# Kernel tuning notes

Measured on AMD Instinct MI355X. Metric: run time of the kernel, lower is better.

## Reference

```python
"""One inference step of a 4-layer hybrid streaming encoder built from parallel head groups.

Each layer computes h = RMSNorm(x) and applies ONE combined projection of h. Its columns are split among
four head groups that all read the same h:
  (A) multi-scale causal pooling over 4 channel groups with trailing windows 2/4/8/16,
  (B) chunk-band softmax attention: own chunk plus the previous 8 chunks, with a clipped relative-position bias,
  (C) gated DeltaNet with a short causal conv on q/k/v, chunked delta rule, and a gated output norm,
  (D) GLA with a low-rank forget gate, chunked.
The four group outputs are concatenated, passed through ONE output projection, and added to x.
Then x += SqReLU-MLP(RMSNorm(x)). A final RMSNorm is applied at the end.

Inputs
  x_prompt     (BATCH, SEQ, D_MODEL): first SEQ frames of new streams, positions 0..SEQ-1
  x_sample     (DEC_BATCH, DEC_SEQ, D_MODEL): next frames of running streams, positions PAST_LEN..
  cache_pool   (DEPTH, DEC_BATCH, POOL_HIST, W_A): last 15 pooling-group input rows
  cache_attn_k (DEPTH, DEC_BATCH, H_B, L_B, DH_B): newest L_B = min(512, PAST_LEN) keys
  cache_attn_v (DEPTH, DEC_BATCH, H_B, L_B, DH_B): matching values
  state_conv   (DEPTH, DEC_BATCH, CONV_W-1, 3*W_C): DeltaNet short-conv buffer (pre-conv q/k/v)
  state_delta  (DEPTH, DEC_BATCH, H_C, DK_C, DV_C): gated DeltaNet state
  state_gla    (DEPTH, DEC_BATCH, H_D, DK_D, DV_D): GLA state
  Per-layer weights are stacked on a leading DEPTH axis; final_norm_g has shape (D_MODEL,).

Output tuple
  y_prompt (BATCH, SEQ, D_MODEL), y_sample (DEC_BATCH, DEC_SEQ, D_MODEL),
  prompt group:
    pool_p (DEPTH, BATCH, 15, W_A)
    k_p, v_p (DEPTH, BATCH, H_B, min(512, SEQ), DH_B)
    conv_p (DEPTH, BATCH, 3, 3*W_C)
    delta_p (DEPTH, BATCH, H_C, DK_C, DV_C)
    gla_p (DEPTH, BATCH, H_D, DK_D, DV_D)
  sample group:
    pool_s (DEPTH, DEC_BATCH, 15, W_A)
    k_s, v_s new rows (DEPTH, DEC_BATCH, H_B, DEC_SEQ, DH_B)
    conv_s (DEPTH, DEC_BATCH, 3, 3*W_C)
    delta_s (DEPTH, DEC_BATCH, H_C, DK_C, DV_C)
    gla_s (DEPTH, DEC_BATCH, H_D, DK_D, DV_D)
"""
import math
import jax
import jax.numpy as jnp
from jax import lax

D_MODEL = 1024
BATCH = 8
SEQ = 2048
DEPTH = 4
DEC_BATCH = 32
DEC_SEQ = 32
PAST_LEN = 2048

CHUNK = 64
W_A = D_MODEL // 4
W_B = D_MODEL // 4
W_C = D_MODEL // 4
W_D = D_MODEL // 4
MIX_WIDTH = W_A + W_B + W_C + W_D
POOL_WINDOWS = (2, 4, 8, 16)
N_POOL = 4
POOL_GW = W_A // N_POOL
POOL_HIST = 15
H_B = 4
DH_B = W_B // H_B
BAND_CHUNKS = 8
ATTN_WINDOW = BAND_CHUNKS * CHUNK
REL_CLIP = 256
H_C = 4
DK_C = W_C // H_C
DV_C = W_C // H_C
CONV_W = 4
QKV_C = 3 * W_C
H_D = 4
DK_D = W_D // (2 * H_D)
DV_D = W_D // H_D
WK_D = H_D * DK_D
GLA_RANK = 16
GLA_GATE_NORM = 16.0
D_FF = 4 * D_MODEL
EPS = 1e-6
NEG_INF = -1e30
PROJ_SIZES = (W_A, 3 * W_B, QKV_C, W_C, H_C, H_C, WK_D, WK_D, W_D, W_D, GLA_RANK)
IN_COLS = W_A + 3 * W_B + QKV_C + W_C + 2 * H_C + 2 * WK_D + 2 * W_D + GLA_RANK


def _rmsnorm(x, g):
    xf = x.astype(jnp.float32)
    y = xf * lax.rsqrt(jnp.mean(xf * xf, axis=-1, keepdims=True) + EPS)
    return (y * g.astype(jnp.float32)).astype(x.dtype)


def _l2norm(x):
    return x * lax.rsqrt(jnp.sum(x * x, axis=-1, keepdims=True) + EPS)


def _split_cols(p):
    parts, off = [], 0
    for n in PROJ_SIZES:
        parts.append(p[..., off:off + n])
        off += n
    return parts


def _rel_bias(table, rel):
    idx = jnp.clip(rel, -REL_CLIP, REL_CLIP) + REL_CLIP
    return table.astype(jnp.float32)[:, idx]


def _to_chunks(t, cs):
    b, n = t.shape[0], t.shape[1] // cs
    t = t.reshape((b, n, cs) + t.shape[2:])
    return jnp.transpose(t, (1, 0, 3, 2) + tuple(range(4, t.ndim)))


def _from_chunks(t):
    n, b, h, cs = t.shape[:4]
    t = jnp.transpose(t, (1, 0, 3, 2) + tuple(range(4, t.ndim)))
    return t.reshape((b, n * cs, h) + t.shape[4:])


def _pool_mixer(u, hist, pos0, w_pool, scale):
    b, t = u.shape[:2]
    ext = jnp.concatenate([hist.astype(u.dtype), u], axis=1)
    ef = ext.astype(jnp.float32)
    c0 = jnp.concatenate([jnp.zeros((b, 1, W_A), jnp.float32), jnp.cumsum(ef, axis=1)], axis=1)
    pos = pos0 + jnp.arange(t)
    groups = []
    for gi, win in enumerate(POOL_WINDOWS):
        lo, hi = gi * POOL_GW, (gi + 1) * POOL_GW
        wsum = (c0[:, POOL_HIST + 1:POOL_HIST + 1 + t, lo:hi]
                - c0[:, POOL_HIST + 1 - win:POOL_HIST + 1 - win + t, lo:hi])
        cnt = jnp.minimum(win, pos + 1).astype(jnp.float32)[None, :, None]
        groups.append(wsum / cnt - ef[:, POOL_HIST:, lo:hi])
    pooled = jnp.stack(groups, axis=2)
    y = jnp.einsum('btgc,gcd->btgd', pooled, w_pool.astype(jnp.float32)).reshape(b, t, W_A)
    return (y * scale.astype(jnp.float32)).astype(u.dtype), ext[:, -POOL_HIST:]


def _band_attention_prompt(q, k, v, table):
    b, t = q.shape[:2]
    nc = t // CHUNK
    nb = BAND_CHUNKS + 1
    qc, kc, vc = (a.astype(jnp.float32).reshape(b, nc, CHUNK, H_B, DH_B) for a in (q, k, v))
    pad = ((0, 0), (BAND_CHUNKS, 0), (0, 0), (0, 0), (0, 0))
    kp, vp = jnp.pad(kc, pad), jnp.pad(vc, pad)
    kband = jnp.concatenate([kp[:, j:j + nc] for j in range(nb)], axis=2)
    vband = jnp.concatenate([vp[:, j:j + nc] for j in range(nb)], axis=2)
    qi = jnp.arange(CHUNK)
    kj = jnp.arange(nb * CHUNK)
    bias = _rel_bias(table, kj[None, :] - BAND_CHUNKS * CHUNK - qi[:, None])
    kpos = (jnp.arange(nc)[:, None] - BAND_CHUNKS) * CHUNK + kj[None, :]
    s = jnp.einsum('bnqhd,bnkhd->bnhqk', qc, kband) * (DH_B ** -0.5) + bias[None, None]
    s = jnp.where((kpos >= 0)[None, :, None, None, :], s, NEG_INF)
    p = jax.nn.softmax(s, axis=-1)
    o = jnp.einsum('bnhqk,bnkhd->bnqhd', p, vband)
    return o.reshape(b, t, W_B).astype(q.dtype)


def _attention_sample(q, k, v, k_cache, v_cache, table):
    b, t = q.shape[:2]
    n_cache = k_cache.shape[2]
    kall = jnp.concatenate([k_cache.astype(jnp.float32), jnp.transpose(k, (0, 2, 1, 3)).astype(jnp.float32)], axis=2)
    vall = jnp.concatenate([v_cache.astype(jnp.float32), jnp.transpose(v, (0, 2, 1, 3)).astype(jnp.float32)], axis=2)
    bias = _rel_bias(table, jnp.arange(n_cache + t)[None, :] - n_cache - jnp.arange(t)[:, None])
    s = jnp.einsum('bqhd,bhkd->bhqk', q.astype(jnp.float32), kall) * (DH_B ** -0.5) + bias[None]
    p = jax.nn.softmax(s, axis=-1)
    o = jnp.einsum('bhqk,bhkd->bqhd', p, vall)
    return o.reshape(b, t, W_B).astype(q.dtype)


def _gated_delta_chunked(q, k, v, g, beta, s0):
    t = q.shape[1]
    cs = min(CHUNK, t)
    xs = tuple(_to_chunks(a, cs) for a in (q, k, v, g, beta))
    incl = jnp.tril(jnp.ones((cs, cs), dtype=bool))
    strict = jnp.tril(jnp.ones((cs, cs), dtype=bool), -1)
    eye = jnp.eye(cs, dtype=jnp.float32)

    def step(S, inp):
        qc, kc, vc, gc, bc = inp
        dv = vc.shape[-1]
        G = jnp.cumsum(gc, axis=-1)
        diff = G[..., :, None] - G[..., None, :]
        dec = jnp.where(incl, jnp.exp(jnp.where(incl, diff, 0.0)), 0.0)
        A = jnp.where(strict, bc[..., :, None] * jnp.einsum('bhid,bhjd->bhij', kc, kc) * dec, 0.0)
        rhs = jnp.concatenate([bc[..., None] * vc, (bc * jnp.exp(G))[..., None] * kc], axis=-1)
        sol = lax.linalg.triangular_solve(A + eye, rhs, left_side=True, lower=True, unit_diagonal=True)
        u, w = sol[..., :dv], sol[..., dv:]
        un = u - jnp.einsum('bhik,bhkv->bhiv', w, S)
        qk = jnp.einsum('bhik,bhjk->bhij', qc, kc) * dec
        o = (jnp.einsum('bhik,bhkv->bhiv', qc * jnp.exp(G)[..., None], S)
             + jnp.einsum('bhij,bhjv->bhiv', qk, un))
        gl = G[..., -1:]
        S = (jnp.exp(gl)[..., None] * S
             + jnp.einsum('bhjk,bhjv->bhkv', kc * jnp.exp(gl - G)[..., None], un))
        return S, o

    s_fin, o = lax.scan(step, s0, xs)
    return _from_chunks(o), s_fin


def _gla_chunked(q, k, v, gk, s0):
    t = q.shape[1]
    cs = min(CHUNK, t)
    xs = tuple(_to_chunks(a, cs) for a in (q, k, v, gk))
    incl = jnp.tril(jnp.ones((cs, cs), dtype=bool))[:, :, None]

    def step(S, inp):
        qc, kc, vc, gc = inp
        G = jnp.cumsum(gc, axis=2)
        diff = G[:, :, :, None, :] - G[:, :, None, :, :]
        dec = jnp.where(incl, jnp.exp(jnp.where(incl, diff, 0.0)), 0.0)
        att = jnp.einsum('bhik,bhjk,bhijk->bhij', qc, kc, dec)
        o = (jnp.einsum('bhik,bhkv->bhiv', qc * jnp.exp(G), S)
             + jnp.einsum('bhij,bhjv->bhiv', att, vc))
        gl = G[:, :, -1:, :]
        S = (jnp.exp(gl[:, :, 0, :])[..., None] * S
             + jnp.einsum('bhjk,bhjv->bhkv', kc * jnp.exp(gl - G), vc))
        return S, o

    s_fin, o = lax.scan(step, s0, xs)
    return _from_chunks(o), s_fin


def _delta_mixer(qkv, z, a, bb, conv_hist, s0, conv_w, a_log, dt_bias, norm_g):
    b, t = qkv.shape[:2]
    ext = jnp.concatenate([conv_hist.astype(qkv.dtype), qkv], axis=1)
    acc = ext[:, 0:t] * conv_w[0]
    for j in range(1, CONV_W):
        acc = acc + ext[:, j:j + t] * conv_w[j]
    c = jax.nn.silu(acc.astype(jnp.float32))
    q = _l2norm(c[..., :W_C].reshape(b, t, H_C, DK_C)) * (DK_C ** -0.5)
    k = _l2norm(c[..., W_C:2 * W_C].reshape(b, t, H_C, DK_C))
    v = c[..., 2 * W_C:].reshape(b, t, H_C, DV_C)
    beta = jax.nn.sigmoid(bb.astype(jnp.float32))
    g = -jnp.exp(a_log.astype(jnp.float32)) * jax.nn.softplus(a.astype(jnp.float32) + dt_bias.astype(jnp.float32))
    o, s_new = _gated_delta_chunked(q, k, v, g, beta, s0.astype(jnp.float32))
    o = _rmsnorm(o, norm_g) * jax.nn.silu(z.astype(jnp.float32).reshape(b, t, H_C, DV_C))
    return o.reshape(b, t, W_C).astype(qkv.dtype), ext[:, -(CONV_W - 1):], s_new


def _gla_mixer(q, k, v, gate, gk_low, s0, w_gk, b_gk, norm_g):
    b, t = q.shape[:2]
    gk = jax.nn.log_sigmoid(jnp.einsum('btr,rk->btk', gk_low.astype(jnp.float32), w_gk.astype(jnp.float32))
                            + b_gk.astype(jnp.float32)) / GLA_GATE_NORM
    qh = q.astype(jnp.float32).reshape(b, t, H_D, DK_D) * (DK_D ** -0.5)
    kh = k.astype(jnp.float32).reshape(b, t, H_D, DK_D)
    vh = v.astype(jnp.float32).reshape(b, t, H_D, DV_D)
    o, s_new = _gla_chunked(qh, kh, vh, gk.reshape(b, t, H_D, DK_D), s0.astype(jnp.float32))
    o = _rmsnorm(o, norm_g) * jax.nn.silu(gate.astype(jnp.float32).reshape(b, t, H_D, DV_D))
    return o.reshape(b, t, W_D).astype(q.dtype), s_new


def _trunk(x, pos0, pool_h, kv_h, conv_h, sd_h, sg_h, w):
    (attn_norm_g, w_in, pool_w, pool_scale, rel_bias, conv_w, a_log, dt_bias, delta_norm_g,
     gla_w_gk, gla_b_gk, gla_norm_g, w_out, mlp_norm_g, w_up, w_down, final_norm_g) = w
    b, t = x.shape[:2]
    new_pool, new_k, new_v, new_conv, new_sd, new_sg = [], [], [], [], [], []
    for l in range(DEPTH):
        h = _rmsnorm(x, attn_norm_g[l])
        (u_a, qkv_b, qkv_c, z_c, a_c, b_c, q_d, k_d, v_d, g_d, gk_d) = _split_cols(
            jnp.einsum('btd,dc->btc', h, w_in[l]))
        y_a, st_pool = _pool_mixer(u_a, pool_h[l], pos0, pool_w[l], pool_scale[l])
        q_b, k_b, v_b = (qkv_b[..., i * W_B:(i + 1) * W_B].reshape(b, t, H_B, DH_B) for i in range(3))
        if kv_h is None:
            y_b = _band_attention_prompt(q_b, k_b, v_b, rel_bias[l])
            keep = min(ATTN_WINDOW, t)
            k_rows, v_rows = k_b[:, t - keep:], v_b[:, t - keep:]
        else:
            y_b = _attention_sample(q_b, k_b, v_b, kv_h[0][l], kv_h[1][l], rel_bias[l])
            k_rows, v_rows = k_b, v_b
        y_c, st_conv, st_d = _delta_mixer(qkv_c, z_c, a_c, b_c, conv_h[l], sd_h[l], conv_w[l],
                                          a_log[l], dt_bias[l], delta_norm_g[l])
        y_d, st_g = _gla_mixer(q_d, k_d, v_d, g_d, gk_d, sg_h[l], gla_w_gk[l], gla_b_gk[l], gla_norm_g[l])
        mix = jnp.concatenate([y_a, y_b, y_c, y_d], axis=-1)
        x = x + jnp.einsum('btc,cd->btd', mix, w_out[l])
        h2 = _rmsnorm(x, mlp_norm_g[l])
        up = jnp.square(jax.nn.relu(jnp.einsum('btd,df->btf', h2, w_up[l])))
        x = x + jnp.einsum('btf,fd->btd', up, w_down[l])
        new_pool.append(st_pool.astype(x.dtype))
        new_k.append(jnp.transpose(k_rows, (0, 2, 1, 3)))
        new_v.append(jnp.transpose(v_rows, (0, 2, 1, 3)))
        new_conv.append(st_conv.astype(x.dtype))
        new_sd.append(st_d.astype(x.dtype))
        new_sg.append(st_g.astype(x.dtype))
    y = _rmsnorm(x, final_norm_g)
    return (y, jnp.stack(new_pool), jnp.stack(new_k), jnp.stack(new_v),
            jnp.stack(new_conv), jnp.stack(new_sd), jnp.stack(new_sg))


def setup_inputs(seed: int = 0) -> dict:
    key = jax.random.key(seed)
    ks = jax.random.split(key, 32)
    f32 = jnp.float32

    def nrm(i, shape, scale):
        return scale * jax.random.normal(ks[i], shape, f32)

    l_b = min(ATTN_WINDOW, PAST_LEN)
    dt = jnp.exp(jax.random.uniform(ks[20], (DEPTH, H_C), f32, math.log(1e-3), math.log(1e-1)))
    return {
        'x_prompt': nrm(0, (BATCH, SEQ, D_MODEL), 1.0),
        'x_sample': nrm(1, (DEC_BATCH, DEC_SEQ, D_MODEL), 1.0),
        'cache_pool': nrm(2, (DEPTH, DEC_BATCH, POOL_HIST, W_A), 1.0),
        'cache_attn_k': nrm(3, (DEPTH, DEC_BATCH, H_B, l_b, DH_B), 1.0),
        'cache_attn_v': nrm(4, (DEPTH, DEC_BATCH, H_B, l_b, DH_B), 1.0),
        'state_conv': nrm(5, (DEPTH, DEC_BATCH, CONV_W - 1, QKV_C), 1.0),
        'state_delta': nrm(6, (DEPTH, DEC_BATCH, H_C, DK_C, DV_C), DK_C ** -0.5),
        'state_gla': nrm(7, (DEPTH, DEC_BATCH, H_D, DK_D, DV_D), 1.0),
        'attn_norm_g': 1.0 + nrm(8, (DEPTH, D_MODEL), 0.05),
        'w_in': nrm(9, (DEPTH, D_MODEL, IN_COLS), D_MODEL ** -0.5),
        'pool_w': nrm(10, (DEPTH, N_POOL, POOL_GW, POOL_GW), POOL_GW ** -0.5),
        'pool_scale': 1.0 + nrm(11, (DEPTH, W_A), 0.1),
        'rel_bias': nrm(12, (DEPTH, H_B, 2 * REL_CLIP + 1), 0.5),
        'conv_w': nrm(13, (DEPTH, CONV_W, QKV_C), CONV_W ** -0.5),
        'a_log': jnp.log(jax.random.uniform(ks[14], (DEPTH, H_C), f32, 1.0, 16.0)),
        'dt_bias': dt + jnp.log(-jnp.expm1(-dt)),
        'delta_norm_g': 1.0 + nrm(15, (DEPTH, DV_C), 0.05),
        'gla_w_gk': nrm(16, (DEPTH, GLA_RANK, WK_D), GLA_RANK ** -0.5),
        'gla_b_gk': nrm(17, (DEPTH, WK_D), 0.1),
        'gla_norm_g': 1.0 + nrm(18, (DEPTH, DV_D), 0.05),
        'w_out': nrm(19, (DEPTH, MIX_WIDTH, D_MODEL), MIX_WIDTH ** -0.5),
        'mlp_norm_g': 1.0 + nrm(21, (DEPTH, D_MODEL), 0.05),
        'w_up': nrm(22, (DEPTH, D_MODEL, D_FF), D_MODEL ** -0.5),
        'w_down': nrm(23, (DEPTH, D_FF, D_MODEL), 0.5 * D_FF ** -0.5),
        'final_norm_g': 1.0 + nrm(24, (D_MODEL,), 0.05),
    }


def reference(x_prompt, x_sample, cache_pool, cache_attn_k, cache_attn_v, state_conv, state_delta,
              state_gla, attn_norm_g, w_in, pool_w, pool_scale, rel_bias, conv_w, a_log, dt_bias,
              delta_norm_g, gla_w_gk, gla_b_gk, gla_norm_g, w_out, mlp_norm_g, w_up, w_down,
              final_norm_g):
    w = (attn_norm_g, w_in, pool_w, pool_scale, rel_bias, conv_w, a_log, dt_bias, delta_norm_g,
         gla_w_gk, gla_b_gk, gla_norm_g, w_out, mlp_norm_g, w_up, w_down, final_norm_g)
    bp = x_prompt.shape[0]
    dtp = x_prompt.dtype
    y_prompt, pool_p, k_p, v_p, conv_p, delta_p, gla_p = _trunk(
        x_prompt, 0,
        jnp.zeros((DEPTH, bp, POOL_HIST, W_A), dtp), None,
        jnp.zeros((DEPTH, bp, CONV_W - 1, QKV_C), dtp),
        jnp.zeros((DEPTH, bp, H_C, DK_C, DV_C), dtp),
        jnp.zeros((DEPTH, bp, H_D, DK_D, DV_D), dtp), w)
    y_sample, pool_s, k_s, v_s, conv_s, delta_s, gla_s = _trunk(
        x_sample, PAST_LEN, cache_pool, (cache_attn_k, cache_attn_v), state_conv,
        state_delta, state_gla, w)
    return (y_prompt, y_sample, pool_p, k_p, v_p, conv_p, delta_p, gla_p,
            pool_s, k_s, v_s, conv_s, delta_s, gla_s)
```

## Files before the change

### kernel.hip

```cpp
#include <hip/hip_runtime.h>
#include <hip/hip_cooperative_groups.h>
#include <cstdio>
#include <cstdint>
namespace cg = cooperative_groups;

#ifndef ONE_LAUNCH
#define ONE_LAUNCH 1
#endif

typedef unsigned short bf16_t;
typedef short bf16x8 __attribute__((ext_vector_type(8)));
typedef float f32x4 __attribute__((ext_vector_type(4)));
typedef unsigned u32x4 __attribute__((ext_vector_type(4)));

constexpr int DM = 1024, NTOK = 17408, NPROMPT = 16384, PC = 2944, INC = 2840, DFF = 4096, DEPTH = 4;
constexpr int C_UA = 0, C_QB = 256, C_KB = 512, C_VB = 768, C_QC = 1024, C_ZC = 1792, C_AC = 2048, C_BC = 2052,
              C_QD = 2056, C_KD = 2184, C_VD = 2312, C_GD = 2568, C_GK = 2824;
constexpr int NITEM = 1152;
constexpr float EPSV = 1e-6f;
constexpr int LDS_BYTES = 77824;

constexpr size_t WB_IN = 0, WB_OUT = (size_t)PC * DM, WB_UP = WB_OUT + (size_t)DM * DM, WB_DN = WB_UP + (size_t)DFF * DM,
                 WB_ELEMS = WB_DN + (size_t)DM * DFF;
constexpr size_t OFF_WB0 = 0, OFF_WB1 = WB_ELEMS * 2, OFF_XRES = OFF_WB1 + WB_ELEMS * 2, OFF_XB = OFF_XRES + (size_t)NTOK * DM * 4,
                 OFF_SSQ = OFF_XB + (size_t)NTOK * DM * 2, OFF_REG = OFF_SSQ + (size_t)16 * NTOK * 4;
constexpr size_t R_P = 0, R_MIX = R_P + (size_t)NTOK * PC * 2, R_DM = R_MIX + (size_t)NTOK * DM * 2, R_DN = R_DM + (size_t)NITEM * 16384,
                 R_DR = R_DN + (size_t)NITEM * 16384, R_DO0 = R_DR + (size_t)NITEM * 8192, R_DS = R_DO0 + (size_t)NITEM * 8192,
                 R_GN = R_DS + (size_t)NITEM * 16384, R_GQ = R_GN + (size_t)NITEM * 8192, R_GO0 = R_GQ + (size_t)NITEM * 4096,
                 R_GD = R_GO0 + (size_t)NITEM * 8192, R_GS = R_GD + (size_t)NITEM * 128, R_END = R_GS + (size_t)NITEM * 8192;
constexpr size_t OFF_BAR = OFF_REG + R_END;
constexpr size_t WS_NEED = OFF_BAR + 16384;
static_assert((size_t)NTOK * DFF * 2 <= R_END, "up overlay");
constexpr size_t O_YP = 0, O_YS = 16777216, O_POOLP = O_YS + 1048576, O_KP = O_POOLP + 122880, O_VP = O_KP + 4194304, O_CONVP = O_VP + 4194304,
                 O_DELTAP = O_CONVP + 73728, O_GLAP = O_DELTAP + 524288, O_POOLS = O_GLAP + 262144, O_KS = O_POOLS + 491520, O_VS = O_KS + 1048576,
                 O_CONVS = O_VS + 1048576, O_DELTAS = O_CONVS + 294912, O_GLAS = O_DELTAS + 2097152;

struct Params {
    const float *x_prompt, *x_sample, *cache_pool, *cache_k, *cache_v, *state_conv, *state_delta, *state_gla;
    const float *attn_norm_g, *w_in, *pool_w, *pool_scale, *rel_bias, *conv_w, *a_log, *dt_bias, *delta_norm_g, *gla_w_gk, *gla_b_gk,
        *gla_norm_g, *w_out, *mlp_norm_g, *w_up, *w_down, *final_norm_g;
    float* out;
    char* ws;
    unsigned* bar;
    int ph_begin, ph_end, use_cg, pad0;
};

__device__ __forceinline__ float bf2f(bf16_t v) { return __uint_as_float(((unsigned)v) << 16); }
__device__ __forceinline__ bf16_t f2bf(float f) { unsigned u = __float_as_uint(f); u += 0x7fffu + ((u >> 16) & 1u); return (bf16_t)(u >> 16); }
__device__ __forceinline__ unsigned pack2(float lo, float hi) { return (unsigned)f2bf(lo) | ((unsigned)f2bf(hi) << 16); }
__device__ __forceinline__ float ldf(const float* p) { return *p; }
__device__ __forceinline__ float ldf(const bf16_t* p) { return bf2f(*p); }
__device__ __forceinline__ float wave_sum(float v) {
#pragma unroll
    for (int o = 32; o; o >>= 1) v += __shfl_xor(v, o);
    return v;
}
__device__ __forceinline__ float siluf(float x) { return x / (1.f + expf(-x)); }

template <typename TA, typename TB>
__device__ __forceinline__ f32x4 mm16(const TA* A, int a_rs, int a_cs, const TB* B, int b_rs, int b_cs, int K, f32x4 acc, int lane) {
    const int i = lane & 15, kq = lane >> 4;
    const TA* ap = A + i * a_rs + kq * a_cs;
    const TB* bp = B + kq * b_rs + i * b_cs;
    for (int k0 = 0; k0 < K; k0 += 32) {
        float a[8], b[8];
#pragma unroll
        for (int u = 0; u < 8; ++u) { a[u] = ldf(ap + (k0 + 4 * u) * a_cs); b[u] = ldf(bp + (k0 + 4 * u) * b_rs); }
#pragma unroll
        for (int u = 0; u < 8; ++u) acc = __builtin_amdgcn_mfma_f32_16x16x4f32(a[u], b[u], acc, 0, 0, 0);
    }
    return acc;
}
template <typename TA, typename TB>
__device__ __forceinline__ f32x4 mm16s(const TA* A, int a_rs, int a_cs, const TB* B, int b_rs, int b_cs, int K, f32x4 acc, int lane) {
    const int i = lane & 15, kq = lane >> 4;
    const TA* ap = A + i * a_rs + kq * a_cs;
    const TB* bp = B + kq * b_rs + i * b_cs;
    for (int k0 = 0; k0 < K; k0 += 16) {
        float a[4], b[4];
#pragma unroll
        for (int u = 0; u < 4; ++u) { a[u] = ldf(ap + (k0 + 4 * u) * a_cs); b[u] = ldf(bp + (k0 + 4 * u) * b_rs); }
#pragma unroll
        for (int u = 0; u < 4; ++u) acc = __builtin_amdgcn_mfma_f32_16x16x4f32(a[u], b[u], acc, 0, 0, 0);
    }
    return acc;
}

__device__ __forceinline__ int tid_opaque() { int t = threadIdx.x; asm volatile("" : "+v"(t)); return t; }
__device__ __forceinline__ const float* xin_row(const Params& p, int row) {
    return row < NPROMPT ? p.x_prompt + (size_t)row * DM : p.x_sample + (size_t)(row - NPROMPT) * DM;
}

__device__ void convert_tile(const float* __restrict__ src, bf16_t* __restrict__ dst, int K, int N, const float* __restrict__ g, int tile, char* lds) {
    float* T = (float*)lds;
    const int nkt = K >> 6, kt = tile % nkt, nt = tile / nkt, t = tid_opaque();
    __syncthreads();
#pragma unroll
    for (int i = 0; i < 4; ++i) {
        const int kl = (t >> 4) + 16 * i, k = kt * 64 + kl, nl = (t & 15) * 4, n0 = nt * 64 + nl;
        float4 v = make_float4(0.f, 0.f, 0.f, 0.f);
        if (n0 < N) v = *(const float4*)(src + (size_t)k * N + n0);
        if (g) { const float s = g[k]; v.x *= s; v.y *= s; v.z *= s; v.w *= s; }
        T[(nl + 0) * 65 + kl] = v.x; T[(nl + 1) * 65 + kl] = v.y; T[(nl + 2) * 65 + kl] = v.z; T[(nl + 3) * 65 + kl] = v.w;
    }
    __syncthreads();
    const int n = t >> 2, kc = (t & 3) * 16;
    const float* r = T + n * 65 + kc;
    uint4 a, b;
    a.x = pack2(r[0], r[1]); a.y = pack2(r[2], r[3]); a.z = pack2(r[4], r[5]); a.w = pack2(r[6], r[7]);
    b.x = pack2(r[8], r[9]); b.y = pack2(r[10], r[11]); b.z = pack2(r[12], r[13]); b.w = pack2(r[14], r[15]);
    bf16_t* d = dst + (size_t)(nt * 64 + n) * K + kt * 64 + kc;
    *(uint4*)d = a; *(uint4*)(d + 8) = b;
}
constexpr int CV_IN = 16 * 46, CV_OUT = 16 * 16, CV_UP = 16 * 64, CV_DN = 64 * 16, CV_TOTAL = CV_IN + CV_OUT + CV_UP + CV_DN;
__device__ void convert_layer_item(const Params& p, int l, int it, char* lds) {
    bf16_t* wb = (bf16_t*)(p.ws + ((l & 1) ? OFF_WB1 : OFF_WB0));
    if (it < CV_IN) convert_tile(p.w_in + (size_t)l * DM * INC, wb + WB_IN, DM, INC, p.attn_norm_g + l * DM, it, lds);
    else if ((it -= CV_IN) < CV_OUT) convert_tile(p.w_out + (size_t)l * DM * DM, wb + WB_OUT, DM, DM, nullptr, it, lds);
    else if ((it -= CV_OUT) < CV_UP) convert_tile(p.w_up + (size_t)l * DM * DFF, wb + WB_UP, DM, DFF, p.mlp_norm_g + l * DM, it, lds);
    else { it -= CV_UP; convert_tile(p.w_down + (size_t)l * DFF * DM, wb + WB_DN, DFF, DM, nullptr, it, lds); }
}

__device__ void prologue_rows(const Params& p, int it) {
    const int w = tid_opaque() >> 6, lane = tid_opaque() & 63, row = it * 4 + w;
    const float* x = xin_row(p, row);
    float* xres = (float*)(p.ws + OFF_XRES) + (size_t)row * DM;
    bf16_t* xb = (bf16_t*)(p.ws + OFF_XB) + (size_t)row * DM;
    float* ssq = (float*)(p.ws + OFF_SSQ);
    float s = 0.f;
#pragma unroll
    for (int i = 0; i < 4; ++i) {
        const int c = lane * 4 + 256 * i;
        float4 v = *(const float4*)(x + c);
        s += v.x * v.x + v.y * v.y + v.z * v.z + v.w * v.w;
        *(float4*)(xres + c) = v;
        uint2 o; o.x = pack2(v.x, v.y); o.y = pack2(v.z, v.w);
        *(uint2*)(xb + c) = o;
    }
    s = wave_sum(s);
    if (lane < 16) ssq[(size_t)row * 16 + lane] = lane == 0 ? s : 0.f;
}

struct EpiP { bf16_t* obf; int ldo; float* xres; bf16_t* xb; const float* ssq_in; float* ssq_out; };
constexpr int GLD = 64;
template <int EPI>
__device__ void gemm_tile(const bf16_t* __restrict__ A, int lda, const bf16_t* __restrict__ Bt, int K, int tm, int tn, const EpiP& e, char* lds) {
    const int t = tid_opaque(), lane = t & 63, w = t >> 6, wm = w >> 1, wn = w & 1, fr = lane & 15, fq = lane >> 4;
    const int lr = t >> 3, lc = (t & 7) * 8, lcs = ((t & 7) ^ ((lr >> 1) & 7)) * 8, rsw = fr >> 1;
    const bf16_t* ag = A + (size_t)(tm * 128 + lr) * lda + lc;
    const bf16_t* bg = Bt + (size_t)(tn * 128 + lr) * K + lc;
    f32x4 acc[4][4];
#pragma unroll
    for (int i = 0; i < 4; ++i)
#pragma unroll
        for (int j = 0; j < 4; ++j) acc[i][j] = (f32x4){0.f, 0.f, 0.f, 0.f};
    u32x4 ra[4], rb[4];
#pragma unroll
    for (int i = 0; i < 4; ++i) { ra[i] = *(const u32x4*)(ag + (size_t)(32 * i) * lda); rb[i] = *(const u32x4*)(bg + (size_t)(32 * i) * K); }
    __syncthreads();
    {
        bf16_t* As = (bf16_t*)lds; bf16_t* Bs = As + 128 * GLD;
#pragma unroll
        for (int i = 0; i < 4; ++i) { *(u32x4*)(As + (lr + 32 * i) * GLD + lcs) = ra[i]; *(u32x4*)(Bs + (lr + 32 * i) * GLD + lcs) = rb[i]; }
    }
    __syncthreads();
    const int nk = K >> 6;
    for (int kt = 0; kt < nk; ++kt) {
        const bf16_t* As = (const bf16_t*)(lds + (kt & 1) * (256 * GLD * 2)); const bf16_t* Bs = As + 128 * GLD;
        if (kt + 1 < nk) {
#pragma unroll
            for (int i = 0; i < 4; ++i) { ra[i] = *(const u32x4*)(ag + (size_t)(32 * i) * lda + (kt + 1) * 64); rb[i] = *(const u32x4*)(bg + (size_t)(32 * i) * K + (kt + 1) * 64); }
        }
#pragma unroll
        for (int kh = 0; kh < 2; ++kh) {
            bf16x8 af[4], bfr[4];
#pragma unroll
            for (int i = 0; i < 4; ++i) {
                af[i] = *(const bf16x8*)(As + (wm * 64 + i * 16 + fr) * GLD + (((kh * 4 + fq) ^ rsw) * 8));
                bfr[i] = *(const bf16x8*)(Bs + (wn * 64 + i * 16 + fr) * GLD + (((kh * 4 + fq) ^ rsw) * 8));
            }
#pragma unroll
            for (int i = 0; i < 4; ++i)
#pragma unroll
                for (int j = 0; j < 4; ++j) acc[i][j] = __builtin_amdgcn_mfma_f32_16x16x32_bf16(bfr[j], af[i], acc[i][j], 0, 0, 0);
        }
        if (kt + 1 < nk) {
            bf16_t* An = (bf16_t*)(lds + ((kt + 1) & 1) * (256 * GLD * 2)); bf16_t* Bn = An + 128 * GLD;
#pragma unroll
            for (int i = 0; i < 4; ++i) { *(u32x4*)(An + (lr + 32 * i) * GLD + lcs) = ra[i]; *(u32x4*)(Bn + (lr + 32 * i) * GLD + lcs) = rb[i]; }
        }
        __syncthreads();
    }
#pragma unroll
    for (int i = 0; i < 4; ++i) {
        const int row = tm * 128 + wm * 64 + i * 16 + fr;
        float rs = 1.f;
        if (EPI == 0 || EPI == 2) {
            const f32x4* pp = (const f32x4*)(e.ssq_in + (size_t)row * 16);
            const f32x4 a = (pp[0] + pp[1]) + (pp[2] + pp[3]);
            rs = rsqrtf(((a[0] + a[1]) + (a[2] + a[3])) * (1.f / DM) + EPSV);
        }
        float sq = 0.f;
#pragma unroll
        for (int j = 0; j < 4; ++j) {
            const int col = tn * 128 + wn * 64 + j * 16 + fq * 4;
            f32x4 v = acc[i][j];
            if (EPI == 0) {
                uint2 o; o.x = pack2(v[0] * rs, v[1] * rs); o.y = pack2(v[2] * rs, v[3] * rs);
                *(uint2*)(e.obf + (size_t)row * e.ldo + col) = o;
            } else if (EPI == 2) {
                float a0 = fmaxf(v[0] * rs, 0.f), a1 = fmaxf(v[1] * rs, 0.f), a2 = fmaxf(v[2] * rs, 0.f), a3 = fmaxf(v[3] * rs, 0.f);
                uint2 o; o.x = pack2(a0 * a0, a1 * a1); o.y = pack2(a2 * a2, a3 * a3);
                *(uint2*)(e.obf + (size_t)row * e.ldo + col) = o;
            } else {
                float4 x = *(const float4*)(e.xres + (size_t)row * DM + col);
                x.x += v[0]; x.y += v[1]; x.z += v[2]; x.w += v[3];
                *(float4*)(e.xres + (size_t)row * DM + col) = x;
                uint2 o; o.x = pack2(x.x, x.y); o.y = pack2(x.z, x.w);
                *(uint2*)(e.xb + (size_t)row * DM + col) = o;
                sq += x.x * x.x + x.y * x.y + x.z * x.z + x.w * x.w;
            }
        }
        if (EPI == 1) {
            sq += __shfl_xor(sq, 16); sq += __shfl_xor(sq, 32);
            if (fq == 0) e.ssq_out[(size_t)row * 16 + tn * 2 + wn] = sq;
        }
    }
}

struct Item { int b, h, c, cs, row0; bool sample; };
__device__ __forceinline__ Item decode_item(int item) {
    Item r;
    if (item < 1024) { r.b = item >> 7; r.h = (item >> 5) & 3; r.c = item & 31; r.cs = 64; r.row0 = r.b * 2048 + r.c * 64; r.sample = false; }
    else { const int s = item - 1024; r.b = s >> 2; r.h = s & 3; r.c = 0; r.cs = 32; r.row0 = NPROMPT + r.b * 32; r.sample = true; }
    return r;
}

__device__ void delta_prep(const Params& p, int l, int item, char* lds) {
    const Item it = decode_item(item);
    const int cs = it.cs, h = it.h, t = tid_opaque(), lane = t & 63, w = t >> 6, fr = lane & 15, fq = lane >> 4;
    float* Ks = (float*)lds;
    float* X = (float*)(lds + 16640);
    float* Am = (float*)(lds + 49664);
    bf16_t* QKm = (bf16_t*)(lds + 66304);
    float* Gs = (float*)(lds + 74752);
    float* Bs = (float*)(lds + 75008);
    const bf16_t* P = (const bf16_t*)(p.ws + OFF_REG + R_P);
    const float* cw = p.conv_w + (size_t)l * 4 * 768;
    const float* hist = p.state_conv + (size_t)(l * 32 + it.b) * 3 * 768;
    bf16_t* Raw = (bf16_t*)(lds + 49664);
    __syncthreads();
    for (int e = t; e < (cs + 3) * 24; e += 256) {
        const int r = e / 24, ci = e - r * 24, which = ci >> 3, d0 = (ci & 7) * 8, tt = r - 3, cwi = which * 256 + h * 64 + d0;
        u32x4 v = (u32x4){0u, 0u, 0u, 0u};
        if (tt >= 0 || (!it.sample && it.c > 0)) v = *(const u32x4*)(P + (size_t)(it.row0 + tt) * PC + C_QC + cwi);
        else if (it.sample) {
            const float4 a = *(const float4*)(hist + (3 + tt) * 768 + cwi), b = *(const float4*)(hist + (3 + tt) * 768 + cwi + 4);
            v[0] = pack2(a.x, a.y); v[1] = pack2(a.z, a.w); v[2] = pack2(b.x, b.y); v[3] = pack2(b.z, b.w);
        }
        *(u32x4*)(Raw + r * 192 + ci * 8) = v;
    }
    __syncthreads();
    for (int e = t; e < cs * 192; e += 256) {
        const int tok = e / 192, ch = e - tok * 192, which = ch >> 6, d = ch & 63, cwi = which * 256 + h * 64 + d;
        float acc = 0.f;
#pragma unroll
        for (int j = 0; j < 4; ++j) acc += bf2f(Raw[(tok + j) * 192 + ch]) * cw[j * 768 + cwi];
        const float cv = siluf(acc);
        if (which == 0) X[tok * 129 + 64 + d] = cv; else if (which == 1) Ks[tok * 65 + d] = cv; else X[tok * 129 + d] = cv;
    }
    __syncthreads();
    for (int tok = w; tok < cs; tok += 4) {
        const float kv = Ks[tok * 65 + lane], qv = X[tok * 129 + 64 + lane];
        const float sk = wave_sum(kv * kv), sq = wave_sum(qv * qv);
        Ks[tok * 65 + lane] = kv * rsqrtf(sk + EPSV);
        X[tok * 129 + 64 + lane] = qv * rsqrtf(sq + EPSV) * 0.125f;
    }
    if (t < cs) {
        const float a = bf2f(P[(size_t)(it.row0 + t) * PC + C_AC + h]), bb = bf2f(P[(size_t)(it.row0 + t) * PC + C_BC + h]);
        const float xs = a + p.dt_bias[l * 4 + h];
        const float sp = xs > 20.f ? xs : log1pf(expf(xs));
        Gs[t] = -expf(p.a_log[l * 4 + h]) * sp;
        Bs[t] = 1.f / (1.f + expf(-bb));
    }
    __syncthreads();
    if (w == 0) {
        float v = lane < cs ? Gs[lane] : 0.f;
#pragma unroll
        for (int o = 1; o < 64; o <<= 1) { const float n = __shfl_up(v, o); if (lane >= o) v += n; }
        if (lane < cs) Gs[lane] = v;
    }
    __syncthreads();
    const bool act = (w * 16 < cs);
    f32x4 qreg[4];
    if (act) {
        f32x4 aK[4], aQ[4];
#pragma unroll
        for (int jt = 0; jt < 4; ++jt) {
            aK[jt] = (f32x4){0.f, 0.f, 0.f, 0.f}; aQ[jt] = aK[jt];
            if (jt * 16 < cs) {
                aK[jt] = mm16(Ks + w * 16 * 65, 65, 1, Ks + jt * 16 * 65, 1, 65, 64, aK[jt], lane);
                aQ[jt] = mm16(X + w * 16 * 129 + 64, 129, 1, Ks + jt * 16 * 65, 1, 65, 64, aQ[jt], lane);
            }
        }
#pragma unroll
        for (int nt = 0; nt < 4; ++nt)
#pragma unroll
            for (int r = 0; r < 4; ++r) { const int i = w * 16 + fq * 4 + r; qreg[nt][r] = X[i * 129 + 64 + nt * 16 + fr] * expf(Gs[i]); }
#pragma unroll
        for (int jt = 0; jt < 4; ++jt)
            if (jt * 16 < cs) {
#pragma unroll
                for (int r = 0; r < 4; ++r) {
                    const int i = w * 16 + fq * 4 + r, j = jt * 16 + fr;
                    const float dec = (j <= i) ? expf(Gs[i] - Gs[j]) : 0.f;
                    Am[i * 65 + j] = (j < i) ? Bs[i] * aK[jt][r] * dec : 0.f;
                    QKm[i * 66 + j] = f2bf(aQ[jt][r] * dec);
                }
            }
    }
    __syncthreads();
    for (int e = t; e < cs * 64; e += 256) {
        const int i = e >> 6, d = e & 63;
        const float b = Bs[i];
        X[i * 129 + 64 + d] = b * expf(Gs[i]) * Ks[i * 65 + d];
        X[i * 129 + d] *= b;
    }
    __syncthreads();
    for (int r0 = 0; r0 < cs; r0 += 16) {
        if (r0 > 0) {
#pragma unroll
            for (int q2 = 0; q2 < 2; ++q2) {
                const int ct = w * 2 + q2;
                f32x4 z = (f32x4){0.f, 0.f, 0.f, 0.f};
                const f32x4 c = mm16s(Am + r0 * 65, 65, 1, X + ct * 16, 129, 1, r0, z, lane);
#pragma unroll
                for (int r = 0; r < 4; ++r) X[(r0 + fq * 4 + r) * 129 + ct * 16 + fr] -= c[r];
            }
            __syncthreads();
        }
        if (t < 128) {
            float x[16];
#pragma unroll
            for (int i = 0; i < 16; ++i) x[i] = X[(r0 + i) * 129 + t];
#pragma unroll
            for (int i = 1; i < 16; ++i) {
                const float* ar = Am + (r0 + i) * 65 + r0;
#pragma unroll
                for (int j = 0; j < i; ++j) x[i] -= ar[j] * x[j];
            }
#pragma unroll
            for (int i = 1; i < 16; ++i) X[(r0 + i) * 129 + t] = x[i];
        }
        __syncthreads();
    }
    const float gl = Gs[cs - 1];
    for (int e = t; e < cs * 64; e += 256) { const int i = e >> 6, d = e & 63; Ks[i * 65 + d] *= expf(gl - Gs[i]); }
    __syncthreads();
    float* oM = (float*)(p.ws + OFF_REG + R_DM) + (size_t)item * 4096;
    float* oN = (float*)(p.ws + OFF_REG + R_DN) + (size_t)item * 4096;
    bf16_t* oR = (bf16_t*)(p.ws + OFF_REG + R_DR) + (size_t)item * 4096;
    bf16_t* oO = (bf16_t*)(p.ws + OFF_REG + R_DO0) + (size_t)item * 4096;
    const float egl = expf(gl);
#pragma unroll
    for (int bt = 0; bt < 4; ++bt) {
        f32x4 z = (f32x4){0.f, 0.f, 0.f, 0.f};
        f32x4 cm = mm16(Ks + w * 16, 1, 65, X + 64 + bt * 16, 129, 1, cs, z, lane);
        f32x4 cn = mm16(Ks + w * 16, 1, 65, X + bt * 16, 129, 1, cs, z, lane);
#pragma unroll
        for (int r = 0; r < 4; ++r) {
            const int a = w * 16 + fq * 4 + r, b = bt * 16 + fr;
            oM[a * 64 + b] = ((a == b) ? egl : 0.f) - cm[r];
            oN[a * 64 + b] = cn[r];
        }
    }
    if (act) {
#pragma unroll
        for (int bt = 0; bt < 4; ++bt) {
            f32x4 z = (f32x4){0.f, 0.f, 0.f, 0.f};
            f32x4 cr = mm16(QKm + w * 16 * 66, 66, 1, X + 64 + bt * 16, 129, 1, cs, z, lane);
            f32x4 co = mm16(QKm + w * 16 * 66, 66, 1, X + bt * 16, 129, 1, cs, z, lane);
#pragma unroll
            for (int r = 0; r < 4; ++r) {
                const int i = w * 16 + fq * 4 + r, b = bt * 16 + fr;
                oR[i * 64 + b] = f2bf(qreg[bt][r] - cr[r]);
                oO[i * 64 + b] = f2bf(co[r]);
            }
        }
    }
}

__device__ void gla_prep(const Params& p, int l, int item, char* lds) {
    const Item it = decode_item(item);
    const int cs = it.cs, h = it.h, t = tid_opaque(), lane = t & 63, w = t >> 6, fr = lane & 15, fq = lane >> 4;
    float* Qg = (float*)lds;
    float* Kn = (float*)(lds + 8448);
    float* Kd = (float*)(lds + 16896);
    float* Gs = (float*)(lds + 25344);
    float* Vs = (float*)(lds + 33792);
    float* Att = (float*)(lds + 50432);
    const bf16_t* P = (const bf16_t*)(p.ws + OFF_REG + R_P);
    float* GL = (float*)(lds + 67072);
    float* WG = (float*)(lds + 71424);
    float* Tot = (float*)(lds + 73472);
    __syncthreads();
    for (int e = t; e < cs * 16; e += 256) GL[(e >> 4) * 17 + (e & 15)] = bf2f(P[(size_t)(it.row0 + (e >> 4)) * PC + C_GK + (e & 15)]);
    for (int e = t; e < 512; e += 256) WG[e] = p.gla_w_gk[(size_t)(l * 16 + (e >> 5)) * 128 + h * 32 + (e & 31)];
    __syncthreads();
    for (int e = t; e < cs * 32; e += 256) {
        const int tok = e >> 5, kk = e & 31;
        const bf16_t* pr = P + (size_t)(it.row0 + tok) * PC;
        Qg[tok * 33 + kk] = bf2f(pr[C_QD + h * 32 + kk]);
        Kn[tok * 33 + kk] = bf2f(pr[C_KD + h * 32 + kk]);
        float x = p.gla_b_gk[l * 128 + h * 32 + kk];
#pragma unroll
        for (int r = 0; r < 16; ++r) x += GL[tok * 17 + r] * WG[r * 32 + kk];
        const float ls = fminf(x, 0.f) - log1pf(expf(-fabsf(x)));
        Gs[tok * 33 + kk] = ls * (1.f / 16.f);
    }
    for (int e = t; e < cs * 64; e += 256) {
        const int tok = e >> 6, d = e & 63;
        Vs[tok * 65 + d] = bf2f(P[(size_t)(it.row0 + tok) * PC + C_VD + h * 64 + d]);
    }
    __syncthreads();
    {
        const int kk = t & 31, part = t >> 5, n = cs >> 3;
        float loc = 0.f;
        for (int i = 0; i < n; ++i) loc += Gs[(part * n + i) * 33 + kk];
        Tot[part * 32 + kk] = loc;
        __syncthreads();
        float base = 0.f;
        for (int pp = 0; pp < part; ++pp) base += Tot[pp * 32 + kk];
        for (int i = 0; i < n; ++i) { base += Gs[(part * n + i) * 33 + kk]; Gs[(part * n + i) * 33 + kk] = base; }
    }
    __syncthreads();
    bf16_t* oQ = (bf16_t*)(p.ws + OFF_REG + R_GQ) + (size_t)item * 2048;
    for (int e = t; e < cs * 32; e += 256) {
        const int tok = e >> 5, kk = e & 31;
        const float G = Gs[tok * 33 + kk], gl = Gs[(cs - 1) * 33 + kk], q = Qg[tok * 33 + kk], k = Kn[tok * 33 + kk];
        const float qg = q * 0.17677669529663687f * expf(G);
        Qg[tok * 33 + kk] = qg; Kn[tok * 33 + kk] = k * expf(-G); Kd[tok * 33 + kk] = k * expf(gl - G);
        oQ[tok * 32 + kk] = f2bf(qg);
    }
    if (t < 32) ((float*)(p.ws + OFF_REG + R_GD))[(size_t)item * 32 + t] = expf(Gs[(cs - 1) * 33 + t]);
    __syncthreads();
    const bool act = (w * 16 < cs);
    if (act) {
#pragma unroll
        for (int jt = 0; jt < 4; ++jt)
            if (jt * 16 < cs) {
                f32x4 z = (f32x4){0.f, 0.f, 0.f, 0.f};
                f32x4 a = mm16(Qg + w * 16 * 33, 33, 1, Kn + jt * 16 * 33, 1, 33, 32, z, lane);
#pragma unroll
                for (int r = 0; r < 4; ++r) { const int i = w * 16 + fq * 4 + r, j = jt * 16 + fr; Att[i * 65 + j] = (j <= i) ? a[r] : 0.f; }
            }
    }
    float* oN = (float*)(p.ws + OFF_REG + R_GN) + (size_t)item * 2048;
#pragma unroll
    for (int q2 = 0; q2 < 2; ++q2) {
        const int tile = w + 4 * q2, at = tile >> 2, vt = tile & 3;
        f32x4 z = (f32x4){0.f, 0.f, 0.f, 0.f};
        f32x4 cn = mm16(Kd + at * 16, 1, 33, Vs + vt * 16, 65, 1, cs, z, lane);
#pragma unroll
        for (int r = 0; r < 4; ++r) oN[(at * 16 + fq * 4 + r) * 64 + vt * 16 + fr] = cn[r];
    }
    __syncthreads();
    if (act) {
        bf16_t* oO = (bf16_t*)(p.ws + OFF_REG + R_GO0) + (size_t)item * 4096;
#pragma unroll
        for (int vt = 0; vt < 4; ++vt) {
            f32x4 z = (f32x4){0.f, 0.f, 0.f, 0.f};
            f32x4 co = mm16(Att + w * 16 * 65, 65, 1, Vs + vt * 16, 65, 1, cs, z, lane);
#pragma unroll
            for (int r = 0; r < 4; ++r) oO[(w * 16 + fq * 4 + r) * 64 + vt * 16 + fr] = f2bf(co[r]);
        }
    }
}

__device__ void delta_scan(const Params& p, int l, int idx, char* lds) {
    const int t = tid_opaque(), lane = t & 63, w = t >> 6, fr = lane & 15, fq = lane >> 4;
    float* Sl = (float*)lds;
    int item0, nsteps, v0; float* outp; const float* s0 = nullptr;
    if (idx < 128) { const int bh = idx >> 2; v0 = (idx & 3) * 16; item0 = bh * 32; nsteps = 32; outp = p.out + O_DELTAP + ((size_t)l * 32 + bh) * 4096; }
    else { const int s = idx - 128, bh = s >> 2; v0 = (s & 3) * 16; item0 = 1024 + bh; nsteps = 1; outp = p.out + O_DELTAS + ((size_t)l * 128 + bh) * 4096;
           s0 = p.state_delta + ((size_t)l * 128 + bh) * 4096; }
    const float* gM = (const float*)(p.ws + OFF_REG + R_DM);
    const float* gN = (const float*)(p.ws + OFF_REG + R_DN);
    float* gS = (float*)(p.ws + OFF_REG + R_DS);
    f32x4 sreg;
#pragma unroll
    for (int r = 0; r < 4; ++r) sreg[r] = s0 ? s0[(w * 16 + fq * 4 + r) * 64 + v0 + fr] : 0.f;
    __syncthreads();
#pragma unroll
    for (int r = 0; r < 4; ++r) Sl[(w * 16 + fq * 4 + r) * 17 + fr] = sreg[r];
    __syncthreads();
    for (int c = 0; c < nsteps; ++c) {
        const size_t ib = (size_t)(item0 + c) * 4096;
        float aM[16];
#pragma unroll
        for (int kk = 0; kk < 16; ++kk) aM[kk] = gM[ib + (w * 16 + fr) * 64 + kk * 4 + fq];
        f32x4 acc;
#pragma unroll
        for (int r = 0; r < 4; ++r) { const int a = w * 16 + fq * 4 + r; acc[r] = gN[ib + a * 64 + v0 + fr]; gS[ib + a * 64 + v0 + fr] = sreg[r]; }
#pragma unroll
        for (int kk = 0; kk < 16; ++kk) acc = __builtin_amdgcn_mfma_f32_16x16x4f32(aM[kk], Sl[(kk * 4 + fq) * 17 + fr], acc, 0, 0, 0);
        __syncthreads();
        sreg = acc;
#pragma unroll
        for (int r = 0; r < 4; ++r) Sl[(w * 16 + fq * 4 + r) * 17 + fr] = sreg[r];
        __syncthreads();
    }
#pragma unroll
    for (int r = 0; r < 4; ++r) outp[(w * 16 + fq * 4 + r) * 64 + v0 + fr] = sreg[r];
}

__device__ void gla_scan(const Params& p, int l, int idx) {
    const int t = tid_opaque();
    int item0, nsteps, e; float* outp; float S = 0.f;
    if (idx < 256) { const int bh = idx >> 3; e = (idx & 7) * 256 + t; item0 = bh * 32; nsteps = 32; outp = p.out + O_GLAP + ((size_t)l * 32 + bh) * 2048; }
    else { const int s = idx - 256, bh = s >> 3; e = (s & 7) * 256 + t; item0 = 1024 + bh; nsteps = 1; outp = p.out + O_GLAS + ((size_t)l * 128 + bh) * 2048;
           S = p.state_gla[((size_t)l * 128 + bh) * 2048 + e]; }
    const float* gN = (const float*)(p.ws + OFF_REG + R_GN);
    const float* gD = (const float*)(p.ws + OFF_REG + R_GD);
    float* gS = (float*)(p.ws + OFF_REG + R_GS);
    const int a = e >> 6;
    for (int c = 0; c < nsteps; ++c) {
        const size_t ib = (size_t)(item0 + c);
        gS[ib * 2048 + e] = S;
        S = gD[ib * 32 + a] * S + gN[ib * 2048 + e];
    }
    outp[e] = S;
}

__device__ void attn_item(const Params& p, int l, int item, char* lds) {
    bf16_t* Ks = (bf16_t*)lds;
    bf16_t* Vt = (bf16_t*)(lds + 9216);
    float* bias = (float*)(lds + 18432);
    const bf16_t* P = (const bf16_t*)(p.ws + OFF_REG + R_P);
    bf16_t* mix = (bf16_t*)(p.ws + OFF_REG + R_MIX);
    const int t = tid_opaque(), lane = t & 63, w = t >> 6, fr = lane & 15, fq = lane >> 4;
    int b, h, c = 0, nq, qrow0, nkb, kb0 = 0; bool sample;
    if (item < 1024) { b = item >> 7; c = (item >> 2) & 31; h = item & 3; nq = 64; qrow0 = b * 2048 + c * 64; kb0 = c > 8 ? c - 8 : 0; nkb = c - kb0 + 1; sample = false; }
    else { const int s = item - 1024; b = s >> 2; h = s & 3; nq = 32; qrow0 = NPROMPT + b * 32; nkb = 9; sample = true; }
    __syncthreads();
    for (int i = t; i < 513; i += 256) bias[i] = p.rel_bias[(size_t)(l * 4 + h) * 513 + i];
    const bool act = (w * 16 < nq);
    bf16x8 qf0 = {0, 0, 0, 0, 0, 0, 0, 0}, qf1 = qf0;
    if (act) { const bf16_t* qp = P + (size_t)(qrow0 + w * 16 + fr) * PC + C_QB + h * 64 + fq * 8; qf0 = *(const bf16x8*)qp; qf1 = *(const bf16x8*)(qp + 32); }
    float m = -1e30f, lsum = 0.f;
    f32x4 o[4];
#pragma unroll
    for (int i = 0; i < 4; ++i) o[i] = (f32x4){0.f, 0.f, 0.f, 0.f};
    const int qi = w * 16 + fr;
    const int key = t >> 2, dc = (t & 3) * 16;
    for (int kb = 0; kb < nkb; ++kb) {
        int nvalid = 64, relbase;
        uint4 k0, k1, v0, v1;
        if (!sample) {
            relbase = (kb0 + kb - c) * 64;
            const bf16_t* kp = P + (size_t)(b * 2048 + (kb0 + kb) * 64 + key) * PC + C_KB + h * 64 + dc;
            k0 = *(const uint4*)kp; k1 = *(const uint4*)(kp + 8); v0 = *(const uint4*)(kp + 256); v1 = *(const uint4*)(kp + 264);
        } else if (kb < 8) {
            relbase = kb * 64 - 512;
            const size_t off = ((((size_t)l * 32 + b) * 4 + h) * 512 + kb * 64 + key) * 64 + dc;
            const float4* kp = (const float4*)(p.cache_k + off); const float4* vp = (const float4*)(p.cache_v + off);
            float4 a = kp[0], bb = kp[1], cc = kp[2], dd = kp[3];
            k0.x = pack2(a.x, a.y); k0.y = pack2(a.z, a.w); k0.z = pack2(bb.x, bb.y); k0.w = pack2(bb.z, bb.w);
            k1.x = pack2(cc.x, cc.y); k1.y = pack2(cc.z, cc.w); k1.z = pack2(dd.x, dd.y); k1.w = pack2(dd.z, dd.w);
            a = vp[0]; bb = vp[1]; cc = vp[2]; dd = vp[3];
            v0.x = pack2(a.x, a.y); v0.y = pack2(a.z, a.w); v0.z = pack2(bb.x, bb.y); v0.w = pack2(bb.z, bb.w);
            v1.x = pack2(cc.x, cc.y); v1.y = pack2(cc.z, cc.w); v1.z = pack2(dd.x, dd.y); v1.w = pack2(dd.z, dd.w);
        } else {
            relbase = 0; nvalid = 32;
            k0 = make_uint4(0, 0, 0, 0); k1 = k0; v0 = k0; v1 = k0;
            if (key < 32) {
                const bf16_t* kp = P + (size_t)(NPROMPT + b * 32 + key) * PC + C_KB + h * 64 + dc;
                k0 = *(const uint4*)kp; k1 = *(const uint4*)(kp + 8); v0 = *(const uint4*)(kp + 256); v1 = *(const uint4*)(kp + 264);
            }
        }
        __syncthreads();
        *(uint4*)(Ks + key * 72 + dc) = k0; *(uint4*)(Ks + key * 72 + dc + 8) = k1;
        {
            const unsigned vv[8] = {v0.x, v0.y, v0.z, v0.w, v1.x, v1.y, v1.z, v1.w};
#pragma unroll
            for (int j = 0; j < 8; ++j) { Vt[(dc + 2 * j) * 72 + key] = (bf16_t)(vv[j] & 0xffffu); Vt[(dc + 2 * j + 1) * 72 + key] = (bf16_t)(vv[j] >> 16); }
        }
        __syncthreads();
        if (act) {
            f32x4 s[4];
#pragma unroll
            for (int tt = 0; tt < 4; ++tt) {
                const bf16_t* kr = Ks + (tt * 16 + fr) * 72 + fq * 8;
                f32x4 z = (f32x4){0.f, 0.f, 0.f, 0.f};
                z = __builtin_amdgcn_mfma_f32_16x16x32_bf16(*(const bf16x8*)kr, qf0, z, 0, 0, 0);
                z = __builtin_amdgcn_mfma_f32_16x16x32_bf16(*(const bf16x8*)(kr + 32), qf1, z, 0, 0, 0);
                s[tt] = z;
            }
            float mb = -1e30f;
#pragma unroll
            for (int tt = 0; tt < 4; ++tt)
#pragma unroll
                for (int r = 0; r < 4; ++r) {
                    const int kj = tt * 16 + fq * 4 + r;
                    int rel = relbase + kj - qi; rel = rel < -256 ? -256 : (rel > 256 ? 256 : rel);
                    float sc = s[tt][r] * 0.125f + bias[rel + 256];
                    sc = (kj < nvalid) ? sc : -1e30f;
                    s[tt][r] = sc; mb = fmaxf(mb, sc);
                }
            mb = fmaxf(mb, __shfl_xor(mb, 16)); mb = fmaxf(mb, __shfl_xor(mb, 32));
            const float mn = fmaxf(m, mb), alpha = __expf(m - mn);
            m = mn;
            float ps = 0.f;
#pragma unroll
            for (int tt = 0; tt < 4; ++tt)
#pragma unroll
                for (int r = 0; r < 4; ++r) { const float pv = __expf(s[tt][r] - mn); s[tt][r] = pv; ps += pv; }
            lsum = lsum * alpha + ps;
#pragma unroll
            for (int dt = 0; dt < 4; ++dt) o[dt] *= alpha;
#pragma unroll
            for (int u = 0; u < 2; ++u) {
                union { bf16x8 v; unsigned q[4]; } pf;
                pf.q[0] = pack2(s[2 * u][0], s[2 * u][1]); pf.q[1] = pack2(s[2 * u][2], s[2 * u][3]);
                pf.q[2] = pack2(s[2 * u + 1][0], s[2 * u + 1][1]); pf.q[3] = pack2(s[2 * u + 1][2], s[2 * u + 1][3]);
#pragma unroll
                for (int dt = 0; dt < 4; ++dt) {
                    const bf16_t* vr = Vt + (dt * 16 + fr) * 72 + u * 32 + fq * 4;
                    union { bf16x8 v; uint2 q[2]; } vf;
                    vf.q[0] = *(const uint2*)vr; vf.q[1] = *(const uint2*)(vr + 16);
                    o[dt] = __builtin_amdgcn_mfma_f32_16x16x32_bf16(vf.v, pf.v, o[dt], 0, 0, 0);
                }
            }
        }
    }
    if (act) {
        lsum += __shfl_xor(lsum, 16); lsum += __shfl_xor(lsum, 32);
        const float inv = 1.f / lsum;
        bf16_t* op = mix + (size_t)(qrow0 + qi) * DM + 256 + h * 64 + fq * 4;
#pragma unroll
        for (int dt = 0; dt < 4; ++dt) { uint2 ov; ov.x = pack2(o[dt][0] * inv, o[dt][1] * inv); ov.y = pack2(o[dt][2] * inv, o[dt][3] * inv); *(uint2*)(op + dt * 16) = ov; }
    }
}

__device__ void delta_out(const Params& p, int l, int item, char* lds) {
    const Item it = decode_item(item);
    const int cs = it.cs, h = it.h, t = tid_opaque(), lane = t & 63, w = t >> 6, fr = lane & 15, fq = lane >> 4;
    bf16_t* Rl = (bf16_t*)lds;
    float* Sl = (float*)(lds + 8448);
    const bf16_t* gR = (const bf16_t*)(p.ws + OFF_REG + R_DR) + (size_t)item * 4096;
    const bf16_t* gO = (const bf16_t*)(p.ws + OFF_REG + R_DO0) + (size_t)item * 4096;
    const float* gS = (const float*)(p.ws + OFF_REG + R_DS) + (size_t)item * 4096;
    const bf16_t* P = (const bf16_t*)(p.ws + OFF_REG + R_P);
    bf16_t* mix = (bf16_t*)(p.ws + OFF_REG + R_MIX);
    __syncthreads();
    for (int e = t; e < cs * 64; e += 256) Rl[(e >> 6) * 66 + (e & 63)] = gR[e];
    for (int e = t; e < 4096; e += 256) Sl[(e >> 6) * 65 + (e & 63)] = gS[e];
    __syncthreads();
    if (w * 16 < cs) {
        f32x4 acc[4]; float ss[4] = {0.f, 0.f, 0.f, 0.f};
#pragma unroll
        for (int vt = 0; vt < 4; ++vt) {
#pragma unroll
            for (int r = 0; r < 4; ++r) acc[vt][r] = bf2f(gO[(w * 16 + fq * 4 + r) * 64 + vt * 16 + fr]);
            acc[vt] = mm16(Rl + w * 16 * 66, 66, 1, Sl + vt * 16, 65, 1, 64, acc[vt], lane);
#pragma unroll
            for (int r = 0; r < 4; ++r) ss[r] += acc[vt][r] * acc[vt][r];
        }
#pragma unroll
        for (int r = 0; r < 4; ++r) {
            float s = ss[r];
            s += __shfl_xor(s, 1); s += __shfl_xor(s, 2); s += __shfl_xor(s, 4); s += __shfl_xor(s, 8);
            const float rs = rsqrtf(s * (1.f / 64.f) + EPSV);
            const int row = it.row0 + w * 16 + fq * 4 + r;
#pragma unroll
            for (int vt = 0; vt < 4; ++vt) {
                const int v = vt * 16 + fr;
                const float z = bf2f(P[(size_t)row * PC + C_ZC + h * 64 + v]);
                mix[(size_t)row * DM + 512 + h * 64 + v] = f2bf(acc[vt][r] * rs * p.delta_norm_g[l * 64 + v] * siluf(z));
            }
        }
    }
}
__device__ void gla_out(const Params& p, int l, int item, char* lds) {
    const Item it = decode_item(item);
    const int cs = it.cs, h = it.h, t = tid_opaque(), lane = t & 63, w = t >> 6, fr = lane & 15, fq = lane >> 4;
    bf16_t* Ql = (bf16_t*)lds;
    float* Sl = (float*)(lds + 4352);
    const bf16_t* gQ = (const bf16_t*)(p.ws + OFF_REG + R_GQ) + (size_t)item * 2048;
    const bf16_t* gO = (const bf16_t*)(p.ws + OFF_REG + R_GO0) + (size_t)item * 4096;
    const float* gS = (const float*)(p.ws + OFF_REG + R_GS) + (size_t)item * 2048;
    const bf16_t* P = (const bf16_t*)(p.ws + OFF_REG + R_P);
    bf16_t* mix = (bf16_t*)(p.ws + OFF_REG + R_MIX);
    __syncthreads();
    for (int e = t; e < cs * 32; e += 256) Ql[(e >> 5) * 34 + (e & 31)] = gQ[e];
    for (int e = t; e < 2048; e += 256) Sl[(e >> 6) * 65 + (e & 63)] = gS[e];
    __syncthreads();
    if (w * 16 < cs) {
        f32x4 acc[4]; float ss[4] = {0.f, 0.f, 0.f, 0.f};
#pragma unroll
        for (int vt = 0; vt < 4; ++vt) {
#pragma unroll
            for (int r = 0; r < 4; ++r) acc[vt][r] = bf2f(gO[(w * 16 + fq * 4 + r) * 64 + vt * 16 + fr]);
            acc[vt] = mm16(Ql + w * 16 * 34, 34, 1, Sl + vt * 16, 65, 1, 32, acc[vt], lane);
#pragma unroll
            for (int r = 0; r < 4; ++r) ss[r] += acc[vt][r] * acc[vt][r];
        }
#pragma unroll
        for (int r = 0; r < 4; ++r) {
            float s = ss[r];
            s += __shfl_xor(s, 1); s += __shfl_xor(s, 2); s += __shfl_xor(s, 4); s += __shfl_xor(s, 8);
            const float rs = rsqrtf(s * (1.f / 64.f) + EPSV);
            const int row = it.row0 + w * 16 + fq * 4 + r;
#pragma unroll
            for (int vt = 0; vt < 4; ++vt) {
                const int v = vt * 16 + fr;
                const float z = bf2f(P[(size_t)row * PC + C_GD + h * 64 + v]);
                mix[(size_t)row * DM + 768 + h * 64 + v] = f2bf(acc[vt][r] * rs * p.gla_norm_g[l * 64 + v] * siluf(z));
            }
        }
    }
}

__device__ void pool_item(const Params& p, int l, int item, char* lds) {
    const int tile = item >> 2, g = item & 3, win = 2 << g;
    const int t = tid_opaque(), lane = t & 63, w = t >> 6, fr = lane & 15, fq = lane >> 4;
    float* Wl = (float*)lds;
    float* U = (float*)(lds + 16640);
    float* Pl = (float*)(lds + 28672);
    const bf16_t* P = (const bf16_t*)(p.ws + OFF_REG + R_P);
    bf16_t* mix = (bf16_t*)(p.ws + OFF_REG + R_MIX);
    int b, t0, row0; bool sample;
    if (tile < 512) { b = tile >> 6; t0 = (tile & 63) * 32; row0 = b * 2048 + t0; sample = false; }
    else { b = tile - 512; t0 = 0; row0 = NPROMPT + b * 32; sample = true; }
    __syncthreads();
    for (int e = t; e < 4096; e += 256) Wl[(e >> 6) * 65 + (e & 63)] = p.pool_w[((size_t)(l * 4 + g) * 64) * 64 + e];
    for (int e = t; e < 47 * 64; e += 256) {
        const int r = e >> 6, ch = e & 63, tt = r - 15;
        float v;
        if (t0 + tt >= 0) v = bf2f(P[(size_t)(row0 + tt) * PC + C_UA + g * 64 + ch]);
        else v = sample ? p.cache_pool[((size_t)(l * 32 + b) * 15 + (15 + tt)) * 256 + g * 64 + ch] : 0.f;
        U[e] = v;
    }
    __syncthreads();
    for (int e = t; e < 32 * 64; e += 256) {
        const int tt = e >> 6, ch = e & 63;
        float s = 0.f;
        for (int j = 0; j < win; ++j) s += U[(15 + tt - j) * 64 + ch];
        const int pos1 = t0 + tt + 1;
        const float cnt = (sample || pos1 > win) ? (float)win : (float)pos1;
        Pl[tt * 65 + ch] = s / cnt - U[(15 + tt) * 64 + ch];
    }
    __syncthreads();
#pragma unroll
    for (int mt = 0; mt < 2; ++mt) {
        f32x4 z = (f32x4){0.f, 0.f, 0.f, 0.f};
        f32x4 y = mm16(Pl + mt * 16 * 65, 65, 1, Wl + w * 16, 65, 1, 64, z, lane);
        const int d = g * 64 + w * 16 + fr;
        const float sc = p.pool_scale[l * 256 + d];
#pragma unroll
        for (int r = 0; r < 4; ++r) mix[(size_t)(row0 + mt * 16 + fq * 4 + r) * DM + d] = f2bf(y[r] * sc);
    }
}

__device__ void copy_outs(const Params& p, int l) {
    const bf16_t* P = (const bf16_t*)(p.ws + OFF_REG + R_P);
    const size_t gt = (size_t)blockIdx.x * 256 + tid_opaque(), gs = (size_t)gridDim.x * 256;
    for (size_t e = gt; e < 2 * 1048576; e += gs) {
        const int kv = (int)(e >> 20), r = (int)(e & 1048575), d = r & 63, j = (r >> 6) & 511, h = (r >> 15) & 3, b = r >> 17;
        p.out[(kv ? O_VP : O_KP) + (size_t)l * 1048576 + r] = bf2f(P[(size_t)(b * 2048 + 1536 + j) * PC + (kv ? C_VB : C_KB) + h * 64 + d]);
    }
    for (size_t e = gt; e < 2 * 262144; e += gs) {
        const int kv = (int)(e >> 18), r = (int)(e & 262143), d = r & 63, j = (r >> 6) & 31, h = (r >> 11) & 3, b = r >> 13;
        p.out[(kv ? O_VS : O_KS) + (size_t)l * 262144 + r] = bf2f(P[(size_t)(NPROMPT + b * 32 + j) * PC + (kv ? C_VB : C_KB) + h * 64 + d]);
    }
    for (size_t e = gt; e < 40 * 3840; e += gs) {
        const int bb = (int)(e / 3840), r = (int)(e % 3840), rr = r >> 8, ch = r & 255;
        if (bb < 8) p.out[O_POOLP + (size_t)l * 30720 + e] = bf2f(P[(size_t)(bb * 2048 + 2033 + rr) * PC + C_UA + ch]);
        else p.out[O_POOLS + (size_t)l * 122880 + (e - 30720)] = bf2f(P[(size_t)(NPROMPT + (bb - 8) * 32 + 17 + rr) * PC + C_UA + ch]);
    }
    for (size_t e = gt; e < 40 * 2304; e += gs) {
        const int bb = (int)(e / 2304), r = (int)(e % 2304), rr = r / 768, ch = r % 768;
        if (bb < 8) p.out[O_CONVP + (size_t)l * 18432 + e] = bf2f(P[(size_t)(bb * 2048 + 2045 + rr) * PC + C_QC + ch]);
        else p.out[O_CONVS + (size_t)l * 73728 + (e - 18432)] = bf2f(P[(size_t)(NPROMPT + (bb - 8) * 32 + 29 + rr) * PC + C_QC + ch]);
    }
}

__device__ void final_rows(const Params& p, int it) {
    const int w = tid_opaque() >> 6, lane = tid_opaque() & 63, row = it * 4 + w;
    const float* xres = (const float*)(p.ws + OFF_XRES) + (size_t)row * DM;
    const f32x4* pp = (const f32x4*)((const float*)(p.ws + OFF_SSQ) + (size_t)row * 16);
    const f32x4 pa = (pp[0] + pp[1]) + (pp[2] + pp[3]);
    const float rs = rsqrtf(((pa[0] + pa[1]) + (pa[2] + pa[3])) * (1.f / DM) + EPSV);
    float* y = p.out + (size_t)row * DM;
#pragma unroll
    for (int i = 0; i < 4; ++i) {
        const int c = lane * 4 + 256 * i;
        float4 v = *(const float4*)(xres + c); const float4 g = *(const float4*)(p.final_norm_g + c);
        v.x *= rs * g.x; v.y *= rs * g.y; v.z *= rs * g.z; v.w *= rs * g.w;
        *(float4*)(y + c) = v;
    }
}

__device__ void run_phase(const Params& p, int ph, char* lds) {
    const int G = gridDim.x, B = blockIdx.x;
    if (ph == 0) {
        for (int it = B; it < CV_TOTAL + NTOK / 4; it += G) {
            if (it < CV_TOTAL) convert_layer_item(p, 0, it, lds); else prologue_rows(p, it - CV_TOTAL);
        }
        return;
    }
    if (ph == 1 + 7 * DEPTH) { for (int it = B; it < NTOK / 4; it += G) final_rows(p, it); return; }
    const int l = (ph - 1) / 7, sp = (ph - 1) % 7;
    const bf16_t* wb = (const bf16_t*)(p.ws + ((l & 1) ? OFF_WB1 : OFF_WB0));
    float* ssq = (float*)(p.ws + OFF_SSQ);
    bf16_t* xb = (bf16_t*)(p.ws + OFF_XB);
    float* xres = (float*)(p.ws + OFF_XRES);
    EpiP e{};
    if (sp == 0) {
        e.obf = (bf16_t*)(p.ws + OFF_REG + R_P); e.ldo = PC; e.ssq_in = ssq;
        for (int it = B; it < 136 * 23; it += G) gemm_tile<0>(xb, DM, wb + WB_IN, DM, it / 23, it % 23, e, lds);
    } else if (sp == 1) {
        for (int it = B; it < 2 * NITEM; it += G) { if (it < NITEM) delta_prep(p, l, it, lds); else gla_prep(p, l, it - NITEM, lds); }
    } else if (sp == 2) {
        for (int it = B; it < 128 + 256 + NITEM + 512 + 1024; it += G) {
            int i = it;
            if (i < 128) delta_scan(p, l, i, lds);
            else if ((i -= 128) < 256) gla_scan(p, l, i);
            else if ((i -= 256) < NITEM) attn_item(p, l, i, lds);
            else if ((i -= NITEM) < 512) delta_scan(p, l, 128 + i, lds);
            else gla_scan(p, l, 256 + (i - 512));
        }
    } else if (sp == 3) {
        const int ncv = (l + 1 < DEPTH) ? CV_TOTAL : 0;
        for (int it = B; it < 2 * NITEM + 2176 + ncv; it += G) {
            int i = it;
            if (i < NITEM) delta_out(p, l, i, lds);
            else if ((i -= NITEM) < NITEM) gla_out(p, l, i, lds);
            else if ((i -= NITEM) < 2176) pool_item(p, l, i, lds);
            else convert_layer_item(p, l + 1, i - 2176, lds);
        }
        copy_outs(p, l);
    } else if (sp == 4) {
        e.xres = xres; e.xb = xb; e.ssq_out = ssq;
        for (int it = B; it < 136 * 8; it += G) gemm_tile<1>((const bf16_t*)(p.ws + OFF_REG + R_MIX), DM, wb + WB_OUT, DM, it / 8, it % 8, e, lds);
    } else if (sp == 5) {
        e.obf = (bf16_t*)(p.ws + OFF_REG); e.ldo = DFF; e.ssq_in = ssq;
        for (int it = B; it < 136 * 32; it += G) gemm_tile<2>(xb, DM, wb + WB_UP, DM, it / 32, it % 32, e, lds);
    } else {
        e.xres = xres; e.xb = xb; e.ssq_out = ssq;
        for (int it = B; it < 136 * 8; it += G) gemm_tile<1>((const bf16_t*)(p.ws + OFF_REG), DFF, wb + WB_DN, DFF, it / 8, it % 8, e, lds);
    }
}

#define XB_TMO      128
#define XB_XCNT(j)  (256  + 64 * (j))
#define XB_XSUB(j)  (1280 + 64 * (j))
#define XB_XGEN(j)  (2304 + 64 * (j))
#define XB_TOP      3328
#define XB_TOPGEN   3392
#define XCD_BAR_WORDS 3456
#define XB_SPIN_CAP (1u << 22)
#define LAS __attribute__((address_space(3)))
__device__ __forceinline__ unsigned xb_ld(unsigned* p)              { return __hip_atomic_load(p, __ATOMIC_RELAXED, __HIP_MEMORY_SCOPE_AGENT); }
__device__ __forceinline__ unsigned xb_add(unsigned* p, unsigned v) { return __hip_atomic_fetch_add(p, v, __ATOMIC_RELAXED, __HIP_MEMORY_SCOPE_AGENT); }
__device__ __forceinline__ unsigned xb_xcc_id() { return (unsigned)__builtin_amdgcn_s_getreg((3 << 11) | 20) & 0xFu; }
#define XB_SPIN(cond, bar) do { unsigned _sp = 0; while (cond) { __builtin_amdgcn_s_sleep(1); \
    if ((++_sp & 255u) == 0u) { if (xb_ld(&(bar)[XB_TMO])) break; if (_sp > XB_SPIN_CAP) { atomicAdd(&(bar)[XB_TMO], 1u); break; } } } } while (0)
struct XcdBarrier { unsigned* bar; unsigned x; volatile LAS unsigned* st; };
__device__ __forceinline__ XcdBarrier xcd_barrier_post(unsigned* bar, volatile LAS unsigned* st) {
    XcdBarrier b; b.bar = bar; b.x = xb_xcc_id(); b.st = st;
    if (threadIdx.x == 0) (void)xb_add(&bar[XB_XCNT(b.x)], 1u);
    return b;
}
__device__ __forceinline__ void xcd_barrier_complete(unsigned* bar, unsigned x, unsigned& nloc, unsigned& nx) {
    const unsigned G = gridDim.x * gridDim.y * gridDim.z;
    unsigned sum, cnt, mine, sp = 0u;
    for (;;) {
        sum = 0u; cnt = 0u; mine = 0u;
#pragma unroll
        for (unsigned j = 0; j < 16; ++j) { const unsigned c = xb_ld(&bar[XB_XCNT(j)]); sum += c; cnt += (c > 0u) ? 1u : 0u; mine = (j == x) ? c : mine; }
        if (sum == G) break;
        __builtin_amdgcn_s_sleep(1);
        if ((++sp & 255u) == 0u) { if (xb_ld(&bar[XB_TMO])) break; if (sp > XB_SPIN_CAP) { atomicAdd(&bar[XB_TMO], 1u); break; } }
    }
    nloc = mine > 0u ? mine : 1u; nx = cnt > 0u ? cnt : 1u;
}
__device__ __forceinline__ void xcd_barrier(const XcdBarrier& b) {
    asm volatile("s_waitcnt vmcnt(0)" ::: "memory");
    __syncthreads();
    if (threadIdx.x == 0) {
        unsigned* bar = b.bar;
        __builtin_amdgcn_s_waitcnt(0);
        unsigned nloc = b.st[0], nx = b.st[1];
        if (nloc == 0u) { xcd_barrier_complete(bar, b.x, nloc, nx); b.st[0] = nloc; b.st[1] = nx; }
        const unsigned old = xb_add(&bar[XB_XSUB(b.x)], 1u);
        const unsigned gen = old / nloc;
        if (old + 1u == (gen + 1u) * nloc) {
            __builtin_amdgcn_fence(__ATOMIC_RELEASE, "agent");
            asm volatile("s_waitcnt vmcnt(0)" ::: "memory");
            const unsigned og = xb_add(&bar[XB_TOP], 1u);
            const unsigned tg = og / nx;
            if (og + 1u == (tg + 1u) * nx) xb_add(&bar[XB_TOPGEN], 1u);
            else XB_SPIN(xb_ld(&bar[XB_TOPGEN]) == tg, bar);
            __builtin_amdgcn_fence(__ATOMIC_ACQUIRE, "agent");
            xb_add(&bar[XB_XGEN(b.x)], 1u);
            asm volatile("s_waitcnt vmcnt(0)" ::: "memory");
        } else {
            XB_SPIN(xb_ld(&bar[XB_XGEN(b.x)]) == gen, bar);
            __builtin_amdgcn_fence(__ATOMIC_ACQUIRE, "agent");
            asm volatile("s_waitcnt vmcnt(0)" ::: "memory");
        }
    }
    __syncthreads();
}

constexpr int NPHASE = 2 + 7 * DEPTH;
constexpr unsigned PROBE_REP = 0x1111111u;

__global__ void __launch_bounds__(256, 2) mega(Params p) {
    extern __shared__ __attribute__((aligned(16))) char lds[];
    volatile LAS unsigned* st = (volatile LAS unsigned*)(lds + LDS_BYTES - 16);
    if (threadIdx.x == 0) { st[0] = 0u; st[1] = 0u; }
    __syncthreads();
    XcdBarrier xb = xcd_barrier_post(p.bar, st);
    for (int ph = p.ph_begin; ph < p.ph_end; ++ph) {
        const int sp_ = (ph >= 1 && ph <= 7 * DEPTH) ? (ph - 1) % 7 : -1;
        const int reps = sp_ < 0 ? 1 : ((PROBE_REP >> (4 * sp_)) & 15);
        for (int r = 0; r < reps; ++r) { run_phase(p, ph, lds); if (r + 1 < reps) xcd_barrier(xb); }
        if (ph + 1 < p.ph_end) { if (p.use_cg) cg::this_grid().sync(); else xcd_barrier(xb); }
    }
}

extern "C" void kernel_launch(void* const* d_in, const int* in_sizes, int n_in, void* d_out, int out_size, void* d_ws, size_t ws_size, hipStream_t stream) {
    static int grid_blocks = 0;
    if (!grid_blocks) {
        int dev = 0, cus = 0, per_cu = 0;
        hipGetDevice(&dev);
        hipDeviceGetAttribute(&cus, hipDeviceAttributeMultiprocessorCount, dev);
        hipFuncSetAttribute((const void*)mega, hipFuncAttributeMaxDynamicSharedMemorySize, LDS_BYTES);
        hipOccupancyMaxActiveBlocksPerMultiprocessor(&per_cu, mega, 256, LDS_BYTES);
        if (per_cu < 1) per_cu = 1;
        grid_blocks = cus * per_cu;
    }
    if (ws_size < WS_NEED) { fprintf(stderr, "workspace too small: %zu < %zu\n", ws_size, (size_t)WS_NEED); return; }
    Params p{};
    const float** f = (const float**)&p;
    for (int i = 0; i < 25; ++i) f[i] = (const float*)d_in[i];
    p.out = (float*)d_out; p.ws = (char*)d_ws; p.bar = (unsigned*)((char*)d_ws + OFF_BAR); p.use_cg = 0; p.pad0 = 0;
    hipMemsetAsync(p.bar, 0, XCD_BAR_WORDS * 4, stream);
#if ONE_LAUNCH
    p.ph_begin = 0; p.ph_end = NPHASE;
    void* args[] = {&p};
    hipError_t e = hipLaunchCooperativeKernel((void*)mega, dim3(grid_blocks), dim3(256), args, LDS_BYTES, stream);
    if (e != hipSuccess) fprintf(stderr, "cooperative launch failed: %s (grid %d)\n", hipGetErrorString(e), grid_blocks);
#else
    for (int ph = 0; ph < NPHASE; ++ph) {
        p.ph_begin = ph; p.ph_end = ph + 1;
        hipLaunchKernelGGL(mega, dim3(grid_blocks), dim3(256), LDS_BYTES, stream, p);
    }
#endif
}
```

Measured before the change: 4.995 ms.

## Replace GEMM tiles with 256x256 direct-to-LDS pipelined kernel in 512-thread blocks

Swaps the 128x128 register-staged GEMM for a 256x256-tile, 8-wave GEMM that loads global memory straight into LDS with global_load_lds. It uses a swizzled LDS layout, a double-buffered half-tile pipeline that prefetches the next tile across unit boundaries, and an XCD-aware grouped tile order. Blocks grow to 512 threads with doubled LDS, and non-GEMM phases run two independent 256-thread halves per block. The projection width is padded to 3072 to fit the 256 tiling, which adds some wasted columns and gives fewer, larger blocks for the non-GEMM work.

```diff
diff --git a/kernel.hip b/kernel.hip
--- a/kernel.hip
+++ b/kernel.hip
@@ -13,12 +13,12 @@
 typedef float f32x4 __attribute__((ext_vector_type(4)));
 typedef unsigned u32x4 __attribute__((ext_vector_type(4)));
 
-constexpr int DM = 1024, NTOK = 17408, NPROMPT = 16384, PC = 2944, INC = 2840, DFF = 4096, DEPTH = 4;
+constexpr int DM = 1024, NTOK = 17408, NPROMPT = 16384, PC = 3072, INC = 2840, DFF = 4096, DEPTH = 4;
 constexpr int C_UA = 0, C_QB = 256, C_KB = 512, C_VB = 768, C_QC = 1024, C_ZC = 1792, C_AC = 2048, C_BC = 2052,
               C_QD = 2056, C_KD = 2184, C_VD = 2312, C_GD = 2568, C_GK = 2824;
 constexpr int NITEM = 1152;
 constexpr float EPSV = 1e-6f;
-constexpr int LDS_BYTES = 77824;
+constexpr int HALF_LDS = 77824, LDS_BYTES = 2 * HALF_LDS;
 
 constexpr size_t WB_IN = 0, WB_OUT = (size_t)PC * DM, WB_UP = WB_OUT + (size_t)DM * DM, WB_DN = WB_UP + (size_t)DFF * DM,
                  WB_ELEMS = WB_DN + (size_t)DM * DFF;
@@ -30,6 +30,7 @@
                  R_GD = R_GO0 + (size_t)NITEM * 8192, R_GS = R_GD + (size_t)NITEM * 128, R_END = R_GS + (size_t)NITEM * 8192;
 constexpr size_t OFF_BAR = OFF_REG + R_END;
 constexpr size_t WS_NEED = OFF_BAR + 16384;
+static_assert(WS_NEED <= 419197120, "workspace");
 static_assert((size_t)NTOK * DFF * 2 <= R_END, "up overlay");
 constexpr size_t O_YP = 0, O_YS = 16777216, O_POOLP = O_YS + 1048576, O_KP = O_POOLP + 122880, O_VP = O_KP + 4194304, O_CONVP = O_VP + 4194304,
                  O_DELTAP = O_CONVP + 73728, O_GLAP = O_DELTAP + 524288, O_POOLS = O_GLAP + 262144, O_KS = O_POOLS + 491520, O_VS = O_KS + 1048576,
@@ -86,7 +87,7 @@
     return acc;
 }
 
-__device__ __forceinline__ int tid_opaque() { int t = threadIdx.x; asm volatile("" : "+v"(t)); return t; }
+__device__ __forceinline__ int tid_opaque() { int t = threadIdx.x & 255; asm volatile("" : "+v"(t)); return t; }
 __device__ __forceinline__ const float* xin_row(const Params& p, int row) {
     return row < NPROMPT ? p.x_prompt + (size_t)row * DM : p.x_sample + (size_t)(row - NPROMPT) * DM;
 }
@@ -112,7 +113,7 @@
     bf16_t* d = dst + (size_t)(nt * 64 + n) * K + kt * 64 + kc;
     *(uint4*)d = a; *(uint4*)(d + 8) = b;
 }
-constexpr int CV_IN = 16 * 46, CV_OUT = 16 * 16, CV_UP = 16 * 64, CV_DN = 64 * 16, CV_TOTAL = CV_IN + CV_OUT + CV_UP + CV_DN;
+constexpr int CV_IN = 16 * 48, CV_OUT = 16 * 16, CV_UP = 16 * 64, CV_DN = 64 * 16, CV_TOTAL = CV_IN + CV_OUT + CV_UP + CV_DN;
 __device__ void convert_layer_item(const Params& p, int l, int it, char* lds) {
     bf16_t* wb = (bf16_t*)(p.ws + ((l & 1) ? OFF_WB1 : OFF_WB0));
     if (it < CV_IN) convert_tile(p.w_in + (size_t)l * DM * INC, wb + WB_IN, DM, INC, p.attn_norm_g + l * DM, it, lds);
@@ -141,91 +142,215 @@
     if (lane < 16) ssq[(size_t)row * 16 + lane] = lane == 0 ? s : 0.f;
 }
 
-struct EpiP { bf16_t* obf; int ldo; float* xres; bf16_t* xb; const float* ssq_in; float* ssq_out; };
-constexpr int GLD = 64;
-template <int EPI>
-__device__ void gemm_tile(const bf16_t* __restrict__ A, int lda, const bf16_t* __restrict__ Bt, int K, int tm, int tn, const EpiP& e, char* lds) {
-    const int t = tid_opaque(), lane = t & 63, w = t >> 6, wm = w >> 1, wn = w & 1, fr = lane & 15, fq = lane >> 4;
-    const int lr = t >> 3, lc = (t & 7) * 8, lcs = ((t & 7) ^ ((lr >> 1) & 7)) * 8, rsw = fr >> 1;
-    const bf16_t* ag = A + (size_t)(tm * 128 + lr) * lda + lc;
-    const bf16_t* bg = Bt + (size_t)(tn * 128 + lr) * K + lc;
-    f32x4 acc[4][4];
-#pragma unroll
-    for (int i = 0; i < 4; ++i)
-#pragma unroll
-        for (int j = 0; j < 4; ++j) acc[i][j] = (f32x4){0.f, 0.f, 0.f, 0.f};
-    u32x4 ra[4], rb[4];
-#pragma unroll
-    for (int i = 0; i < 4; ++i) { ra[i] = *(const u32x4*)(ag + (size_t)(32 * i) * lda); rb[i] = *(const u32x4*)(bg + (size_t)(32 * i) * K); }
-    __syncthreads();
-    {
-        bf16_t* As = (bf16_t*)lds; bf16_t* Bs = As + 128 * GLD;
-#pragma unroll
-        for (int i = 0; i < 4; ++i) { *(u32x4*)(As + (lr + 32 * i) * GLD + lcs) = ra[i]; *(u32x4*)(Bs + (lr + 32 * i) * GLD + lcs) = rb[i]; }
-    }
-    __syncthreads();
-    const int nk = K >> 6;
-    for (int kt = 0; kt < nk; ++kt) {
-        const bf16_t* As = (const bf16_t*)(lds + (kt & 1) * (256 * GLD * 2)); const bf16_t* Bs = As + 128 * GLD;
-        if (kt + 1 < nk) {
-#pragma unroll
-            for (int i = 0; i < 4; ++i) { ra[i] = *(const u32x4*)(ag + (size_t)(32 * i) * lda + (kt + 1) * 64); rb[i] = *(const u32x4*)(bg + (size_t)(32 * i) * K + (kt + 1) * 64); }
-        }
-#pragma unroll
-        for (int kh = 0; kh < 2; ++kh) {
-            bf16x8 af[4], bfr[4];
-#pragma unroll
-            for (int i = 0; i < 4; ++i) {
-                af[i] = *(const bf16x8*)(As + (wm * 64 + i * 16 + fr) * GLD + (((kh * 4 + fq) ^ rsw) * 8));
-                bfr[i] = *(const bf16x8*)(Bs + (wn * 64 + i * 16 + fr) * GLD + (((kh * 4 + fq) ^ rsw) * 8));
-            }
-#pragma unroll
-            for (int i = 0; i < 4; ++i)
-#pragma unroll
-                for (int j = 0; j < 4; ++j) acc[i][j] = __builtin_amdgcn_mfma_f32_16x16x32_bf16(bfr[j], af[i], acc[i][j], 0, 0, 0);
-        }
-        if (kt + 1 < nk) {
-            bf16_t* An = (bf16_t*)(lds + ((kt + 1) & 1) * (256 * GLD * 2)); bf16_t* Bn = An + 128 * GLD;
-#pragma unroll
-            for (int i = 0; i < 4; ++i) { *(u32x4*)(An + (lr + 32 * i) * GLD + lcs) = ra[i]; *(u32x4*)(Bn + (lr + 32 * i) * GLD + lcs) = rb[i]; }
-        }
-        __syncthreads();
-    }
-#pragma unroll
-    for (int i = 0; i < 4; ++i) {
-        const int row = tm * 128 + wm * 64 + i * 16 + fr;
-        float rs = 1.f;
-        if (EPI == 0 || EPI == 2) {
-            const f32x4* pp = (const f32x4*)(e.ssq_in + (size_t)row * 16);
-            const f32x4 a = (pp[0] + pp[1]) + (pp[2] + pp[3]);
-            rs = rsqrtf(((a[0] + a[1]) + (a[2] + a[3])) * (1.f / DM) + EPSV);
-        }
-        float sq = 0.f;
-#pragma unroll
-        for (int j = 0; j < 4; ++j) {
-            const int col = tn * 128 + wn * 64 + j * 16 + fq * 4;
-            f32x4 v = acc[i][j];
-            if (EPI == 0) {
-                uint2 o; o.x = pack2(v[0] * rs, v[1] * rs); o.y = pack2(v[2] * rs, v[3] * rs);
-                *(uint2*)(e.obf + (size_t)row * e.ldo + col) = o;
-            } else if (EPI == 2) {
-                float a0 = fmaxf(v[0] * rs, 0.f), a1 = fmaxf(v[1] * rs, 0.f), a2 = fmaxf(v[2] * rs, 0.f), a3 = fmaxf(v[3] * rs, 0.f);
-                uint2 o; o.x = pack2(a0 * a0, a1 * a1); o.y = pack2(a2 * a2, a3 * a3);
-                *(uint2*)(e.obf + (size_t)row * e.ldo + col) = o;
+namespace pg8 {
+#define PG8_LAS __attribute__((address_space(3)))
+typedef unsigned short bf16_t;
+typedef short bf16x8 __attribute__((ext_vector_type(8)));
+typedef float f32x4 __attribute__((ext_vector_type(4)));
+typedef unsigned u32x4 __attribute__((ext_vector_type(4)));
+constexpr int BM = 256, BK = 64, HALF = 128, HTB = HALF * BK * 2  , STAGE_BYTES = 8 * HTB, NXCD = 8, WGM = 8;
+
+__host__ __device__ __forceinline__ int lds_byte(int r, int c) { const int st = (r >> 4) * 2 + (c >> 5), rr = r & 15, cc = c & 31, ob = rr * 64 + cc * 2; return st * 1024 + (ob ^ (((ob >> 9) & 1) << 5)); }
+__host__ __device__ __forceinline__ void stage_rc(int b, int& R, int& C) { const int st = b / 1024, sb = b % 1024, swz = sb ^ (((sb >> 9) & 1) << 5); R = (st >> 1) * 16 + swz / 64; C = (st & 1) * 32 + (swz % 64) / 2; }
+__host__ __device__ __forceinline__ int perm32(int rho) { const int n = rho >> 4, i = rho & 15; return 8 * (i >> 2) + 4 * n + (i & 3); }
+
+struct Unit { int pm, pn; };
+struct Gemm { const bf16_t* A; const bf16_t* Bt; int M, N, K; };
+
+struct StaticOrder {
+    int nM, nN, nwg, G, c;
+    __host__ __device__ void init(int M, int N, int G_, int c_) { nM = M / BM; nN = N / BM; nwg = nM * nN; G = G_; c = c_; }
+    __host__ __device__ bool next(int i, Unit& u) const {
+        const long L = (long)i * G + c; if (L >= nwg) return false;
+        int wgid = (int)L; { const int q = nwg / NXCD, r = nwg % NXCD, xcd = wgid % NXCD, off = wgid / NXCD; wgid = (xcd < r ? xcd * (q + 1) : r * (q + 1) + (xcd - r) * q) + off; }
+        const int nig = WGM * nN, gid = wgid / nig, fm = gid * WGM, gsz = (nM - fm) < WGM ? (nM - fm) : WGM;
+        u.pm = fm + ((wgid % nig) % gsz); u.pn = (wgid % nig) / gsz; return true;
+    }
+    __device__ __forceinline__ void a_ready(const Unit&) const {}
+    __device__ __forceinline__ void done(const Unit&) const {}
+};
+__device__ __forceinline__ unsigned cvt_pk_bf16(float lo, float hi) { unsigned r; asm volatile("v_cvt_pk_bf16_f32 %0, %1, %2" : "=v"(r) : "v"(lo), "v"(hi)); return r; }
+template <class Epi, class Sched, bool ALIGN_EPI = false, bool SP2 = false>
+__device__ __forceinline__ void gemm_phase(PG8_LAS unsigned char* lds, const Gemm g, const Sched& S, const Epi& E) {
+    int tid_ = threadIdx.x; asm volatile("" : "+v"(tid_));
+    const int tid = tid_, wid = __builtin_amdgcn_readfirstlane(tid >> 6), lane = tid & 63, wr = wid >> 2, wc = wid & 3, fr = lane & 15, fq = lane >> 4;
+    const int K = g.K, nt = K / BK;
+    unsigned voffA[2], voffB[2];
+#pragma unroll
+    for (int i = 0; i < 2; ++i) { int R, C; stage_rc(tid * 16 + i * 8192, R, C); const int Rb = Epi::PERM ? ((R & ~31) + perm32(R & 31)) : R;
+        voffA[i] = (unsigned)(R * K + C) * 2u; voffB[i] = (unsigned)(Rb * K + C) * 2u; }
+    const size_t kstep = (size_t)(BK * 2);
+    const size_t hstep = (size_t)HALF * K * 2;
+    const size_t tstep = 2 * hstep;
+    const unsigned ldsw = (unsigned)wid * 1024u;
+    const int aoff = lds_byte(wr * 64 + fr, fq * 8), boff = lds_byte(wc * 32 + fr, fq * 8);
+#define PG8_SA(b, h) (((b) * 2 + (h)) * HTB)
+#define PG8_SB(b, h) ((4 + (b) * 2 + (h)) * HTB)
+#define PG8_STAGE(bufoff, gbase, voff) do { _Pragma("unroll") for (int _i = 0; _i < 2; ++_i) \
+        __builtin_amdgcn_global_load_lds((const unsigned*)((const char*)(gbase) + (voff)[_i]), (PG8_LAS unsigned*)(lds + (bufoff) + ldsw + _i * 8192), 16, 0, 0); } while (0)
+#define PG8_LDA(dst, b, h) do { _Pragma("unroll") for (int m = 0; m < 4; ++m) _Pragma("unroll") for (int k = 0; k < 2; ++k) dst[m][k] = *(const PG8_LAS bf16x8*)(lds + PG8_SA(b, h) + aoff + m * 2048 + k * 1024); } while (0)
+#define PG8_LDB(dst, b, h) do { _Pragma("unroll") for (int n = 0; n < 2; ++n) _Pragma("unroll") for (int k = 0; k < 2; ++k) dst[n][k] = *(const PG8_LAS bf16x8*)(lds + PG8_SB(b, h) + boff + n * 2048 + k * 1024); } while (0)
+#define PG8_MMA(ai, bj, At, Bt) do { __builtin_amdgcn_s_setprio(1); _Pragma("unroll") for (int m = 0; m < 4; ++m) _Pragma("unroll") for (int n = 0; n < 2; ++n) _Pragma("unroll") for (int k = 0; k < 2; ++k) \
+        acc[ai][bj][m][n] = __builtin_amdgcn_mfma_f32_16x16x32_bf16(Bt[n][k], At[m][k], acc[ai][bj][m][n], 0, 0, 0); __builtin_amdgcn_s_setprio(0); } while (0)
+#define PG8_WAIT_V(n) asm volatile("s_waitcnt vmcnt(" #n ")" ::: "memory")
+#define PG8_WAIT_L(n) asm volatile("s_waitcnt lgkmcnt(" #n ")" ::: "memory")
+#define PG8_BAR __builtin_amdgcn_s_barrier()
+#define PG8_SCHED __builtin_amdgcn_sched_barrier(0)
+    Unit cur, nxt; int ui = 0;
+    if (!S.next(0, cur)) return;
+    f32x4 acc[2][2][4][2];
+#pragma unroll
+    for (int a = 0; a < 2; ++a)
+#pragma unroll
+        for (int b = 0; b < 2; ++b)
+#pragma unroll
+            for (int m = 0; m < 4; ++m)
+#pragma unroll
+                for (int n = 0; n < 2; ++n) acc[a][b][m][n] = (f32x4){0.f, 0.f, 0.f, 0.f};
+    bf16x8 At[4][2], B0[2][2], B1[2][2];
+    const char* cA = (const char*)g.A + (size_t)cur.pm * tstep; const char* cB = (const char*)g.Bt + (size_t)cur.pn * tstep;
+    S.a_ready(cur);
+    if constexpr (SP2) {
+        PG8_STAGE(PG8_SB(0, 0), cB, voffB); PG8_STAGE(PG8_SB(0, 1), cB + hstep, voffB); PG8_STAGE(PG8_SA(0, 0), cA, voffA); PG8_STAGE(PG8_SA(0, 1), cA + hstep, voffA);
+        if (wr == 1) PG8_BAR;
+        PG8_WAIT_V(2); PG8_BAR;
+        PG8_STAGE(PG8_SB(1, 0), cB + kstep, voffB); PG8_STAGE(PG8_SA(1, 0), cA + kstep, voffA); PG8_STAGE(PG8_SB(1, 1), cB + hstep + kstep, voffB);
+        PG8_WAIT_V(6); PG8_BAR;
+    } else {
+        PG8_STAGE(PG8_SB(0, 0), cB, voffB); PG8_STAGE(PG8_SA(0, 0), cA, voffA); PG8_STAGE(PG8_SB(0, 1), cB + hstep, voffB); PG8_STAGE(PG8_SA(0, 1), cA + hstep, voffA);
+        if (wr == 1) PG8_BAR;
+        PG8_WAIT_V(4); PG8_BAR;
+        PG8_STAGE(PG8_SB(1, 0), cB + kstep, voffB); PG8_STAGE(PG8_SA(1, 0), cA + kstep, voffA); PG8_STAGE(PG8_SB(1, 1), cB + hstep + kstep, voffB);
+        PG8_WAIT_V(6); PG8_BAR;
+    }
+    for (;;) {
+        const bool has_next = S.next(ui + 1, nxt);
+        const char* nA = has_next ? (const char*)g.A + (size_t)nxt.pm * tstep : cA; const char* nB = has_next ? (const char*)g.Bt + (size_t)nxt.pn * tstep : cB;
+        for (int t = 0; t < nt; t += 2) {
+            const bool last = (t == nt - 2);
+            const char* a1 = cA + (size_t)(t + 1) * kstep;
+            const char* a2 = last ? nA : cA + (size_t)(t + 2) * kstep; const char* b2 = last ? nB : cB + (size_t)(t + 2) * kstep;
+            const char* a3 = a2 + kstep; const char* b3 = b2 + kstep;
+            if (last && has_next) S.a_ready(nxt);
+            if constexpr (SP2) {
+            PG8_LDB(B0, 0, 0); PG8_LDB(B1, 0, 1); PG8_SCHED; PG8_LDA(At, 0, 0); PG8_STAGE(PG8_SA(1, 1), a1 + hstep, voffA);
+            PG8_WAIT_V(8); PG8_WAIT_L(0); PG8_BAR; PG8_MMA(0, 0, At, B0); PG8_MMA(0, 1, At, B1); PG8_BAR; PG8_SCHED;
+            PG8_LDA(At, 0, 1); PG8_STAGE(PG8_SB(0, 0), b2, voffB); PG8_STAGE(PG8_SB(0, 1), b2 + hstep, voffB); PG8_STAGE(PG8_SA(0, 0), a2, voffA);
+            PG8_WAIT_V(8); PG8_WAIT_L(0); PG8_BAR; PG8_MMA(1, 0, At, B0); PG8_MMA(1, 1, At, B1); PG8_BAR; PG8_SCHED;
+            PG8_LDB(B0, 1, 0); PG8_LDB(B1, 1, 1); PG8_SCHED; PG8_LDA(At, 1, 0); PG8_STAGE(PG8_SA(0, 1), a2 + hstep, voffA);
+            PG8_WAIT_V(8); PG8_WAIT_L(0); PG8_BAR; PG8_MMA(0, 0, At, B0); PG8_MMA(0, 1, At, B1); PG8_BAR; PG8_SCHED;
+            PG8_LDA(At, 1, 1); PG8_STAGE(PG8_SB(1, 0), b3, voffB); PG8_STAGE(PG8_SB(1, 1), b3 + hstep, voffB); PG8_STAGE(PG8_SA(1, 0), a3, voffA);
+            PG8_WAIT_V(8); PG8_WAIT_L(0); PG8_BAR; PG8_MMA(1, 0, At, B0); PG8_MMA(1, 1, At, B1); PG8_BAR; PG8_SCHED;
             } else {
-                float4 x = *(const float4*)(e.xres + (size_t)row * DM + col);
-                x.x += v[0]; x.y += v[1]; x.z += v[2]; x.w += v[3];
-                *(float4*)(e.xres + (size_t)row * DM + col) = x;
-                uint2 o; o.x = pack2(x.x, x.y); o.y = pack2(x.z, x.w);
-                *(uint2*)(e.xb + (size_t)row * DM + col) = o;
-                sq += x.x * x.x + x.y * x.y + x.z * x.z + x.w * x.w;
-            }
-        }
-        if (EPI == 1) {
-            sq += __shfl_xor(sq, 16); sq += __shfl_xor(sq, 32);
-            if (fq == 0) e.ssq_out[(size_t)row * 16 + tn * 2 + wn] = sq;
-        }
-    }
+            PG8_LDB(B0, 0, 0); PG8_SCHED; PG8_LDA(At, 0, 0); PG8_STAGE(PG8_SA(1, 1), a1 + hstep, voffA);
+            PG8_WAIT_L(8); PG8_BAR; PG8_WAIT_L(0); PG8_MMA(0, 0, At, B0); PG8_BAR; PG8_SCHED;
+            PG8_LDB(B1, 0, 1); PG8_STAGE(PG8_SB(0, 0), b2, voffB);
+            PG8_BAR; PG8_WAIT_L(0); PG8_MMA(0, 1, At, B1); PG8_BAR;
+            PG8_LDA(At, 0, 1); PG8_STAGE(PG8_SA(0, 0), a2, voffA);
+            PG8_BAR; PG8_WAIT_L(0); PG8_MMA(1, 0, At, B0); PG8_BAR; PG8_SCHED;
+            PG8_STAGE(PG8_SB(0, 1), b2 + hstep, voffB);
+            PG8_WAIT_V(6); PG8_BAR; PG8_MMA(1, 1, At, B1); PG8_BAR;
+            PG8_LDB(B0, 1, 0); PG8_SCHED; PG8_LDA(At, 1, 0); PG8_STAGE(PG8_SA(0, 1), a2 + hstep, voffA);
+            PG8_WAIT_L(8); PG8_BAR; PG8_WAIT_L(0); PG8_MMA(0, 0, At, B0); PG8_BAR; PG8_SCHED;
+            PG8_LDB(B1, 1, 1); PG8_STAGE(PG8_SB(1, 0), b3, voffB);
+            PG8_BAR; PG8_WAIT_L(0); PG8_MMA(0, 1, At, B1); PG8_BAR;
+            PG8_LDA(At, 1, 1); PG8_STAGE(PG8_SA(1, 0), a3, voffA);
+            PG8_BAR; PG8_WAIT_L(0); PG8_MMA(1, 0, At, B0); PG8_BAR; PG8_SCHED;
+            PG8_STAGE(PG8_SB(1, 1), b3 + hstep, voffB);
+            PG8_WAIT_V(6); PG8_BAR; PG8_MMA(1, 1, At, B1); PG8_BAR;
+            }
+        }
+        if constexpr (ALIGN_EPI) { if (wr == 0) PG8_BAR; }
+        if constexpr (!Epi::AFTER_DRAIN) { E(acc, cur, wr, wc, fr, fq); S.done(cur); }
+        if (!has_next) break;
+#pragma unroll
+        for (int a = 0; a < 2; ++a)
+#pragma unroll
+            for (int b = 0; b < 2; ++b)
+#pragma unroll
+                for (int m = 0; m < 4; ++m)
+#pragma unroll
+                    for (int n = 0; n < 2; ++n) acc[a][b][m][n] = (f32x4){0.f, 0.f, 0.f, 0.f};
+        cur = nxt; cA = nA; cB = nB; ++ui;
+        if constexpr (ALIGN_EPI) { if (wr == 1) PG8_BAR; }
+    }
+    PG8_WAIT_V(0);
+    if constexpr (!ALIGN_EPI) { if (wr == 0) PG8_BAR; }
+    PG8_BAR;
+    if constexpr (Epi::AFTER_DRAIN) { E.fused(acc, cur, wr, wc, fr, fq, lds, wid, lane); S.done(cur); }
+#undef PG8_SA
+#undef PG8_SB
+#undef PG8_STAGE
+#undef PG8_LDA
+#undef PG8_LDB
+#undef PG8_MMA
+#undef PG8_WAIT_V
+#undef PG8_WAIT_L
+#undef PG8_BAR
+#undef PG8_SCHED
+}
+}
+
+__device__ __forceinline__ float row_rstd(const float* ssq, int row) {
+    const f32x4* pp = (const f32x4*)(ssq + (size_t)row * 16);
+    const f32x4 a = (pp[0] + pp[1]) + (pp[2] + pp[3]);
+    return rsqrtf(((a[0] + a[1]) + (a[2] + a[3])) * (1.f / DM) + EPSV);
+}
+template <int ACT> struct EpiNorm {
+    static constexpr bool PERM = true, AFTER_DRAIN = false;
+    bf16_t* O; int ldc; const float* ssq;
+    __device__ __forceinline__ void operator()(const f32x4 (&acc)[2][2][4][2], const pg8::Unit& u, int wr, int wc, int fr, int fq) const {
+        const int row0 = u.pm * 256 + wr * 64 + fr, col0 = u.pn * 256 + wc * 32 + 8 * fq;
+#pragma unroll
+        for (int ai = 0; ai < 2; ++ai)
+#pragma unroll
+            for (int m = 0; m < 4; ++m) {
+                const int row = row0 + ai * 128 + m * 16;
+                const float rs = row_rstd(ssq, row);
+                bf16_t* rowp = O + (size_t)row * ldc + col0;
+#pragma unroll
+                for (int bj = 0; bj < 2; ++bj) {
+                    f32x4 v0 = acc[ai][bj][m][0] * rs, v1 = acc[ai][bj][m][1] * rs;
+                    if (ACT == 1) {
+#pragma unroll
+                        for (int q = 0; q < 4; ++q) { const float a = fmaxf(v0[q], 0.f), b = fmaxf(v1[q], 0.f); v0[q] = a * a; v1[q] = b * b; }
+                    }
+                    u32x4 o; o[0] = pg8::cvt_pk_bf16(v0[0], v0[1]); o[1] = pg8::cvt_pk_bf16(v0[2], v0[3]); o[2] = pg8::cvt_pk_bf16(v1[0], v1[1]); o[3] = pg8::cvt_pk_bf16(v1[2], v1[3]);
+                    *(u32x4*)(rowp + bj * 128) = o;
+                }
+            }
+    }
+};
+struct EpiRes {
+    static constexpr bool PERM = true, AFTER_DRAIN = false;
+    float* xres; bf16_t* xb; float* ssq;
+    __device__ __forceinline__ void operator()(const f32x4 (&acc)[2][2][4][2], const pg8::Unit& u, int wr, int wc, int fr, int fq) const {
+        const int row0 = u.pm * 256 + wr * 64 + fr, col0 = u.pn * 256 + wc * 32 + 8 * fq;
+#pragma unroll
+        for (int ai = 0; ai < 2; ++ai)
+#pragma unroll
+            for (int m = 0; m < 4; ++m) {
+                const int row = row0 + ai * 128 + m * 16;
+                float sq = 0.f;
+#pragma unroll
+                for (int bj = 0; bj < 2; ++bj) {
+                    float* xp = xres + (size_t)row * DM + col0 + bj * 128;
+                    const f32x4 x0 = *(const f32x4*)xp + acc[ai][bj][m][0], x1 = *(const f32x4*)(xp + 4) + acc[ai][bj][m][1];
+                    *(f32x4*)xp = x0; *(f32x4*)(xp + 4) = x1;
+                    u32x4 o; o[0] = pg8::cvt_pk_bf16(x0[0], x0[1]); o[1] = pg8::cvt_pk_bf16(x0[2], x0[3]); o[2] = pg8::cvt_pk_bf16(x1[0], x1[1]); o[3] = pg8::cvt_pk_bf16(x1[2], x1[3]);
+                    *(u32x4*)(xb + (size_t)row * DM + col0 + bj * 128) = o;
+                    sq += (x0[0] * x0[0] + x0[1] * x0[1]) + (x0[2] * x0[2] + x0[3] * x0[3]) + (x1[0] * x1[0] + x1[1] * x1[1]) + (x1[2] * x1[2] + x1[3] * x1[3]);
+                }
+                sq += __shfl_xor(sq, 16); sq += __shfl_xor(sq, 32);
+                if (fq == 0) ssq[(size_t)row * 16 + u.pn * 4 + wc] = sq;
+            }
+    }
+};
+template <class Epi>
+__device__ __forceinline__ void gemm_run(char* lds, const bf16_t* A, const bf16_t* Bt, int N, int K, const Epi& E) {
+    pg8::Gemm g; g.A = A; g.Bt = Bt; g.M = NTOK; g.N = N; g.K = K;
+    pg8::StaticOrder S; S.init(NTOK, N, gridDim.x, blockIdx.x);
+    pg8::gemm_phase<Epi, pg8::StaticOrder, true, true>((PG8_LAS unsigned char*)lds, g, S, E);
 }
 
 struct Item { int b, h, c, cs, row0; bool sample; };
@@ -764,7 +889,8 @@
 
 __device__ void copy_outs(const Params& p, int l) {
     const bf16_t* P = (const bf16_t*)(p.ws + OFF_REG + R_P);
-    const size_t gt = (size_t)blockIdx.x * 256 + tid_opaque(), gs = (size_t)gridDim.x * 256;
+    int t512 = threadIdx.x; asm volatile("" : "+v"(t512));
+    const size_t gt = (size_t)blockIdx.x * 512 + t512, gs = (size_t)gridDim.x * 512;
     for (size_t e = gt; e < 2 * 1048576; e += gs) {
         const int kv = (int)(e >> 20), r = (int)(e & 1048575), d = r & 63, j = (r >> 6) & 511, h = (r >> 15) & 3, b = r >> 17;
         p.out[(kv ? O_VP : O_KP) + (size_t)l * 1048576 + r] = bf2f(P[(size_t)(b * 2048 + 1536 + j) * PC + (kv ? C_VB : C_KB) + h * 64 + d]);
@@ -801,29 +927,38 @@
     }
 }
 
-__device__ void run_phase(const Params& p, int ph, char* lds) {
-    const int G = gridDim.x, B = blockIdx.x;
+#define ITEMS(total) for (int k_ = B; 2 * k_ < (total); k_ += G)
+__device__ void run_phase(const Params& pin, int ph, char* lds0) {
+    Params p = pin;
+#define LAUNDER(f) asm volatile("" : "+s"(p.f))
+    LAUNDER(x_prompt); LAUNDER(x_sample); LAUNDER(cache_pool); LAUNDER(cache_k); LAUNDER(cache_v); LAUNDER(state_conv); LAUNDER(state_delta); LAUNDER(state_gla);
+    LAUNDER(attn_norm_g); LAUNDER(w_in); LAUNDER(pool_w); LAUNDER(pool_scale); LAUNDER(rel_bias); LAUNDER(conv_w); LAUNDER(a_log); LAUNDER(dt_bias); LAUNDER(delta_norm_g);
+    LAUNDER(gla_w_gk); LAUNDER(gla_b_gk); LAUNDER(gla_norm_g); LAUNDER(w_out); LAUNDER(mlp_norm_g); LAUNDER(w_up); LAUNDER(w_down); LAUNDER(final_norm_g);
+    LAUNDER(out); LAUNDER(ws);
+#undef LAUNDER
+    int thr_ = threadIdx.x; asm volatile("" : "+v"(thr_));
+    const int G = gridDim.x, B = blockIdx.x, half = thr_ >> 8;
+    char* lds = lds0 + half * HALF_LDS;
     if (ph == 0) {
-        for (int it = B; it < CV_TOTAL + NTOK / 4; it += G) {
+        ITEMS(CV_TOTAL + NTOK / 4) { const int it = 2 * k_ + half;
             if (it < CV_TOTAL) convert_layer_item(p, 0, it, lds); else prologue_rows(p, it - CV_TOTAL);
         }
         return;
     }
-    if (ph == 1 + 7 * DEPTH) { for (int it = B; it < NTOK / 4; it += G) final_rows(p, it); return; }
+    if (ph == 1 + 7 * DEPTH) { ITEMS(NTOK / 4) { final_rows(p, 2 * k_ + half); } return; }
     const int l = (ph - 1) / 7, sp = (ph - 1) % 7;
     const bf16_t* wb = (const bf16_t*)(p.ws + ((l & 1) ? OFF_WB1 : OFF_WB0));
     float* ssq = (float*)(p.ws + OFF_SSQ);
     bf16_t* xb = (bf16_t*)(p.ws + OFF_XB);
     float* xres = (float*)(p.ws + OFF_XRES);
-    EpiP e{};
     if (sp == 0) {
-        e.obf = (bf16_t*)(p.ws + OFF_REG + R_P); e.ldo = PC; e.ssq_in = ssq;
-        for (int it = B; it < 136 * 23; it += G) gemm_tile<0>(xb, DM, wb + WB_IN, DM, it / 23, it % 23, e, lds);
+        EpiNorm<0> e; e.O = (bf16_t*)(p.ws + OFF_REG + R_P); e.ldc = PC; e.ssq = ssq;
+        gemm_run(lds0, xb, wb + WB_IN, PC, DM, e);
     } else if (sp == 1) {
-        for (int it = B; it < 2 * NITEM; it += G) { if (it < NITEM) delta_prep(p, l, it, lds); else gla_prep(p, l, it - NITEM, lds); }
+        ITEMS(2 * NITEM) { const int it = 2 * k_ + half; if (it < NITEM) delta_prep(p, l, it, lds); else gla_prep(p, l, it - NITEM, lds); }
     } else if (sp == 2) {
-        for (int it = B; it < 128 + 256 + NITEM + 512 + 1024; it += G) {
-            int i = it;
+        ITEMS(128 + 256 + NITEM + 512 + 1024) {
+            int i = 2 * k_ + half;
             if (i < 128) delta_scan(p, l, i, lds);
             else if ((i -= 128) < 256) gla_scan(p, l, i);
             else if ((i -= 256) < NITEM) attn_item(p, l, i, lds);
@@ -832,8 +967,8 @@
         }
     } else if (sp == 3) {
         const int ncv = (l + 1 < DEPTH) ? CV_TOTAL : 0;
-        for (int it = B; it < 2 * NITEM + 2176 + ncv; it += G) {
-            int i = it;
+        ITEMS(2 * NITEM + 2176 + ncv) {
+            int i = 2 * k_ + half;
             if (i < NITEM) delta_out(p, l, i, lds);
             else if ((i -= NITEM) < NITEM) gla_out(p, l, i, lds);
             else if ((i -= NITEM) < 2176) pool_item(p, l, i, lds);
@@ -841,17 +976,16 @@
         }
         copy_outs(p, l);
     } else if (sp == 4) {
-        e.xres = xres; e.xb = xb; e.ssq_out = ssq;
-        for (int it = B; it < 136 * 8; it += G) gemm_tile<1>((const bf16_t*)(p.ws + OFF_REG + R_MIX), DM, wb + WB_OUT, DM, it / 8, it % 8, e, lds);
+        EpiRes e; e.xres = xres; e.xb = xb; e.ssq = ssq;
+        gemm_run(lds0, (const bf16_t*)(p.ws + OFF_REG + R_MIX), wb + WB_OUT, DM, DM, e);
     } else if (sp == 5) {
-        e.obf = (bf16_t*)(p.ws + OFF_REG); e.ldo = DFF; e.ssq_in = ssq;
-        for (int it = B; it < 136 * 32; it += G) gemm_tile<2>(xb, DM, wb + WB_UP, DM, it / 32, it % 32, e, lds);
+        EpiNorm<1> e; e.O = (bf16_t*)(p.ws + OFF_REG); e.ldc = DFF; e.ssq = ssq;
+        gemm_run(lds0, xb, wb + WB_UP, DFF, DM, e);
     } else {
-        e.xres = xres; e.xb = xb; e.ssq_out = ssq;
-        for (int it = B; it < 136 * 8; it += G) gemm_tile<1>((const bf16_t*)(p.ws + OFF_REG), DFF, wb + WB_DN, DFF, it / 8, it % 8, e, lds);
-    }
-}
-
+        EpiRes e; e.xres = xres; e.xb = xb; e.ssq = ssq;
+        gemm_run(lds0, (const bf16_t*)(p.ws + OFF_REG), wb + WB_DN, DM, DFF, e);
+    }
+}
 #define XB_TMO      128
 #define XB_XCNT(j)  (256  + 64 * (j))
 #define XB_XSUB(j)  (1280 + 64 * (j))
@@ -917,7 +1051,7 @@
 constexpr int NPHASE = 2 + 7 * DEPTH;
 constexpr unsigned PROBE_REP = 0x1111111u;
 
-__global__ void __launch_bounds__(256, 2) mega(Params p) {
+__global__ void __launch_bounds__(512, 2) mega(Params p) {
     extern __shared__ __attribute__((aligned(16))) char lds[];
     volatile LAS unsigned* st = (volatile LAS unsigned*)(lds + LDS_BYTES - 16);
     if (threadIdx.x == 0) { st[0] = 0u; st[1] = 0u; }
@@ -938,7 +1072,7 @@
         hipGetDevice(&dev);
         hipDeviceGetAttribute(&cus, hipDeviceAttributeMultiprocessorCount, dev);
         hipFuncSetAttribute((const void*)mega, hipFuncAttributeMaxDynamicSharedMemorySize, LDS_BYTES);
-        hipOccupancyMaxActiveBlocksPerMultiprocessor(&per_cu, mega, 256, LDS_BYTES);
+        hipOccupancyMaxActiveBlocksPerMultiprocessor(&per_cu, mega, 512, LDS_BYTES);
         if (per_cu < 1) per_cu = 1;
         grid_blocks = cus * per_cu;
     }
@@ -951,12 +1085,12 @@
 #if ONE_LAUNCH
     p.ph_begin = 0; p.ph_end = NPHASE;
     void* args[] = {&p};
-    hipError_t e = hipLaunchCooperativeKernel((void*)mega, dim3(grid_blocks), dim3(256), args, LDS_BYTES, stream);
+    hipError_t e = hipLaunchCooperativeKernel((void*)mega, dim3(grid_blocks), dim3(512), args, LDS_BYTES, stream);
     if (e != hipSuccess) fprintf(stderr, "cooperative launch failed: %s (grid %d)\n", hipGetErrorString(e), grid_blocks);
 #else
     for (int ph = 0; ph < NPHASE; ++ph) {
         p.ph_begin = ph; p.ph_end = ph + 1;
-        hipLaunchKernelGGL(mega, dim3(grid_blocks), dim3(256), LDS_BYTES, stream, p);
+        hipLaunchKernelGGL(mega, dim3(grid_blocks), dim3(512), LDS_BYTES, stream, p);
     }
 #endif
 }
```

Result: faster. 4.717 ms (-5.6%).
